# Kernel tuning notes

Measured on AMD Instinct MI355X. Metric: run time of the kernel, lower is better.

The kernel has to match this reference:

```python
"""One inference step (DEPTH layers) of a hybrid decoder whose layers run two token mixers as parallel head groups.

Per layer: h -> RMSNorm -> one combined input projection whose columns are split into
  [gated-DeltaNet q|k|v (short causal conv) | decay logits a | beta logits b | output gate z | MLA q down-proj | MLA kv down-proj + rotary key]
  group A: gated DeltaNet (8 heads, dk=dv=64), chunked delta rule for prompts, per-token recurrence for samples
  group B: multi-head latent attention (8 heads, latent 256, nope 64 + decoupled rope 32, v 64) with per-head QK RMS norm
  concat(groupA 512, groupB 512) -> one output projection -> residual
  RMSNorm -> SwiGLU FFN -> residual; per-layer input embedding p[i] projected to D_MODEL, times sigmoid gate of RMSNorm(h), added to residual.

Inputs: x_prompt (BATCH, SEQ, D_MODEL); x_sample (DEC_BATCH, DEC_SEQ, D_MODEL);
  cache_ckv (DEPTH, N_PHYS, PAGE_SIZE, KV_LORA), cache_krope (DEPTH, N_PHYS, PAGE_SIZE, MLA_ROPE) paged;
  state_gdn (DEPTH, DEC_BATCH, GDN_HEADS, GDN_DK, GDN_DV); state_conv (DEPTH, DEC_BATCH, CONV_WIDTH-1, CONV_DIM);
  page_table (DEC_BATCH, PAST_LEN // PAGE_SIZE) int32; p_prompt (DEPTH, BATCH, SEQ, 256); p_sample (DEPTH, DEC_BATCH, DEC_SEQ, 256); weights.
Output tuple:
  (y_prompt (BATCH, SEQ, D_MODEL), y_sample (DEC_BATCH, DEC_SEQ, D_MODEL),
   ckv_prompt (DEPTH, BATCH, SEQ, KV_LORA), krope_prompt (DEPTH, BATCH, SEQ, MLA_ROPE),
   gdn_state_prompt (DEPTH, BATCH, GDN_HEADS, GDN_DK, GDN_DV), conv_state_prompt (DEPTH, BATCH, CONV_WIDTH-1, CONV_DIM),
   ckv_sample (DEPTH, DEC_BATCH, DEC_SEQ, KV_LORA), krope_sample (DEPTH, DEC_BATCH, DEC_SEQ, MLA_ROPE),
   gdn_state_sample (DEPTH, DEC_BATCH, GDN_HEADS, GDN_DK, GDN_DV), conv_state_sample (DEPTH, DEC_BATCH, CONV_WIDTH-1, CONV_DIM))
"""
import math
import jax, jax.numpy as jnp
from jax import lax

D_MODEL = 1024
BATCH = 8
SEQ = 2048
DEPTH = 1
DEC_BATCH = 32
DEC_SEQ = 1
PAST_LEN = 16384
PAGE_SIZE = 128

PLE_DIM = 256
GDN_HEADS = 8
GDN_DK = 64
GDN_DV = 64
GDN_WIDTH = GDN_HEADS * GDN_DV
GDN_QK_DIM = GDN_HEADS * GDN_DK
CONV_WIDTH = 4
CONV_DIM = 2 * GDN_QK_DIM + GDN_WIDTH
GDN_CHUNK = 64
MLA_HEADS = 8
MLA_NOPE = 64
MLA_ROPE = 32
MLA_VDIM = 64
MLA_QK = MLA_NOPE + MLA_ROPE
MLA_WIDTH = MLA_HEADS * MLA_VDIM
Q_LORA = 384
KV_LORA = 256
ROPE_THETA = 10000.0
ATTN_SCALE = MLA_QK ** -0.5
Q_BLOCK = 128
MIX_WIDTH = GDN_WIDTH + MLA_WIDTH
D_FF = -(-8 * D_MODEL // (3 * 256)) * 256
IN_SPLITS = (CONV_DIM, CONV_DIM + GDN_HEADS, CONV_DIM + 2 * GDN_HEADS,
             CONV_DIM + 2 * GDN_HEADS + GDN_WIDTH,
             CONV_DIM + 2 * GDN_HEADS + GDN_WIDTH + Q_LORA)
IN_DIM = IN_SPLITS[-1] + KV_LORA + MLA_ROPE
EPS = 1e-6


def rmsnorm(x, g):
    xf = x.astype(jnp.float32)
    y = xf * lax.rsqrt(jnp.mean(xf * xf, axis=-1, keepdims=True) + EPS)
    return (y * g.astype(jnp.float32)).astype(x.dtype)


def l2norm(x):
    xf = x.astype(jnp.float32)
    return xf * lax.rsqrt(jnp.sum(xf * xf, axis=-1, keepdims=True) + EPS)


def rope_tables(pos):
    half = MLA_ROPE // 2
    inv_freq = ROPE_THETA ** (-jnp.arange(half, dtype=jnp.float32) / half)
    ang = pos.astype(jnp.float32)[:, None] * inv_freq[None, :]
    return jnp.cos(ang), jnp.sin(ang)


def apply_rope(x, cos, sin):
    extra = x.ndim - 3
    c = cos.reshape(cos.shape[:1] + (1,) * extra + cos.shape[1:])
    s = sin.reshape(sin.shape[:1] + (1,) * extra + sin.shape[1:])
    xf = x.astype(jnp.float32)
    half = MLA_ROPE // 2
    x1, x2 = xf[..., :half], xf[..., half:]
    return jnp.concatenate([x1 * c - x2 * s, x1 * s + x2 * c], axis=-1).astype(x.dtype)


def split_in(z):
    return jnp.split(z, list(IN_SPLITS), axis=-1)


def causal_conv(ext, w):
    s = ext.shape[1] - (CONV_WIDTH - 1)
    y = ext[:, 0:s] * w[0]
    for j in range(1, CONV_WIDTH):
        y = y + ext[:, j:j + s] * w[j]
    return jax.nn.silu(y)


def gdn_prep(conv_out, a, b, a_log, dt_bias):
    bsz, s, _ = conv_out.shape
    q = l2norm(conv_out[..., :GDN_QK_DIM].reshape(bsz, s, GDN_HEADS, GDN_DK)) * (GDN_DK ** -0.5)
    k = l2norm(conv_out[..., GDN_QK_DIM:2 * GDN_QK_DIM].reshape(bsz, s, GDN_HEADS, GDN_DK))
    v = conv_out[..., 2 * GDN_QK_DIM:].reshape(bsz, s, GDN_HEADS, GDN_DV).astype(jnp.float32)
    g = -jnp.exp(a_log.astype(jnp.float32)) * jax.nn.softplus(a.astype(jnp.float32) + dt_bias.astype(jnp.float32))
    beta = jax.nn.sigmoid(b.astype(jnp.float32))
    return q, k, v, g, beta


def gdn_chunked(q, k, v, g, beta):
    bsz, s, h, dk = k.shape
    dv = v.shape[-1]
    c = GDN_CHUNK
    n = s // c

    def to_chunks(t):
        return jnp.moveaxis(t.reshape((bsz, n, c, h) + t.shape[3:]), 3, 1)

    q, k, v, g, beta = [to_chunks(t) for t in (q, k, v, g, beta)]
    gc = jnp.cumsum(g, axis=-1)
    tril = jnp.tril(jnp.ones((c, c), bool))
    strict = jnp.tril(jnp.ones((c, c), bool), -1)
    decay = jnp.exp(jnp.where(tril, gc[..., :, None] - gc[..., None, :], -jnp.inf))
    kb = k * beta[..., None]
    vb = v * beta[..., None]
    a_mat = jnp.where(strict, jnp.einsum('bhncd,bhnsd->bhncs', kb, k) * decay, 0.0)
    eye = jnp.eye(c, dtype=jnp.float32)
    t_inv = lax.linalg.triangular_solve(a_mat + eye, jnp.broadcast_to(eye, a_mat.shape), left_side=True, lower=True)
    u = t_inv @ vb
    w = t_inv @ (kb * jnp.exp(gc)[..., None])
    qk = jnp.einsum('bhncd,bhnsd->bhncs', q, k) * decay
    xs = tuple(jnp.moveaxis(t, 2, 0) for t in (q, k, u, w, gc, qk))

    def step(state, inp):
        q_c, k_c, u_c, w_c, g_c, qk_c = inp
        v_new = u_c - jnp.einsum('bhcd,bhde->bhce', w_c, state)
        o = jnp.einsum('bhcd,bhde->bhce', q_c * jnp.exp(g_c)[..., None], state) + jnp.einsum('bhcs,bhse->bhce', qk_c, v_new)
        g_last = g_c[..., -1]
        state = state * jnp.exp(g_last)[..., None, None] + jnp.einsum(
            'bhcd,bhce->bhde', k_c * jnp.exp(g_last[..., None] - g_c)[..., None], v_new)
        return state, o

    s0 = jnp.zeros((bsz, h, dk, dv), jnp.float32)
    s_fin, o = lax.scan(step, s0, xs)
    o = jnp.moveaxis(o, 0, 2).reshape(bsz, h, s, dv).transpose(0, 2, 1, 3)
    return o, s_fin


def gdn_recurrent(q, k, v, g, beta, s0):
    xs = tuple(jnp.moveaxis(t, 1, 0) for t in (q, k, v, g, beta))

    def step(state, inp):
        q_t, k_t, v_t, g_t, b_t = inp
        state = state * jnp.exp(g_t)[..., None, None]
        delta = (v_t - jnp.einsum('bhd,bhde->bhe', k_t, state)) * b_t[..., None]
        state = state + jnp.einsum('bhd,bhe->bhde', k_t, delta)
        return state, jnp.einsum('bhd,bhde->bhe', q_t, state)

    s_fin, o = lax.scan(step, s0.astype(jnp.float32), xs)
    return jnp.moveaxis(o, 0, 1), s_fin


def gdn_output(o, z, g_out):
    bsz, s = o.shape[:2]
    gate = jax.nn.silu(z.astype(jnp.float32).reshape(bsz, s, GDN_HEADS, GDN_DV))
    return (rmsnorm(o, g_out) * gate).reshape(bsz, s, GDN_WIDTH)


def mla_project(qa, kva, cos, sin, g_q_a, w_q_b, g_q_nope, g_q_rope, g_kv_a, g_k_rope):
    bsz, s = qa.shape[:2]
    q = (rmsnorm(qa, g_q_a) @ w_q_b).reshape(bsz, s, MLA_HEADS, MLA_QK)
    q_nope = rmsnorm(q[..., :MLA_NOPE], g_q_nope)
    q_rope = apply_rope(rmsnorm(q[..., MLA_NOPE:], g_q_rope), cos, sin)
    c_kv = rmsnorm(kva[..., :KV_LORA], g_kv_a)
    k_rope = apply_rope(rmsnorm(kva[..., KV_LORA:], g_k_rope), cos, sin)
    return q_nope, q_rope, c_kv, k_rope


def mla_expand(c_kv, w_kv_b, g_k_nope):
    kv = (c_kv @ w_kv_b).reshape(c_kv.shape[:-1] + (MLA_HEADS, MLA_NOPE + MLA_VDIM))
    return rmsnorm(kv[..., :MLA_NOPE], g_k_nope), kv[..., MLA_NOPE:]


def mla_prompt_attention(q_nope, q_rope, k_nope, k_rope, v):
    bsz, s, h, _ = q_nope.shape
    nb = s // Q_BLOCK
    qn = jnp.moveaxis(q_nope.reshape(bsz, nb, Q_BLOCK, h, MLA_NOPE), 1, 0)
    qr = jnp.moveaxis(q_rope.reshape(bsz, nb, Q_BLOCK, h, MLA_ROPE), 1, 0)
    key_pos = jnp.arange(s)
    kn = k_nope.astype(jnp.float32)
    kr = k_rope.astype(jnp.float32)
    vf = v.astype(jnp.float32)

    def block(args):
        qn_b, qr_b, i = args
        sc = (jnp.einsum('bqhd,bkhd->bhqk', qn_b.astype(jnp.float32), kn)
              + jnp.einsum('bqhd,bkd->bhqk', qr_b.astype(jnp.float32), kr)) * ATTN_SCALE
        qpos = i * Q_BLOCK + jnp.arange(Q_BLOCK)
        sc = jnp.where(qpos[:, None] >= key_pos[None, :], sc, -jnp.inf)
        p = jax.nn.softmax(sc, axis=-1)
        return jnp.einsum('bhqk,bkhd->bqhd', p, vf)

    o = lax.map(block, (qn, qr, jnp.arange(nb)))
    return jnp.moveaxis(o, 0, 1).reshape(bsz, s, h * MLA_VDIM)


def mla_sample_attention(q_nope, q_rope, ckv_new, kr_new, ckv_pool, kr_pool, page_table, w_kv_b, g_k_nope):
    bsz, t, h, _ = q_nope.shape
    qn = q_nope.astype(jnp.float32)
    qr = q_rope.astype(jnp.float32)

    def scores(k_nope, k_rope):
        return (jnp.einsum('bqhd,bkhd->bhqk', qn, k_nope.astype(jnp.float32))
                + jnp.einsum('bqhd,bkd->bhqk', qr, k_rope.astype(jnp.float32))) * ATTN_SCALE

    kn, vv = mla_expand(ckv_new, w_kv_b, g_k_nope)
    causal = jnp.tril(jnp.ones((t, t), bool))
    sc = jnp.where(causal, scores(kn, kr_new), -jnp.inf)
    m = sc.max(axis=-1)
    p = jnp.exp(sc - m[..., None])
    l = p.sum(axis=-1)
    acc = jnp.einsum('bhqk,bkhd->bhqd', p, vv.astype(jnp.float32))

    def page_step(carry, pages):
        m, l, acc = carry
        kn_p, v_p = mla_expand(ckv_pool[pages], w_kv_b, g_k_nope)
        sc_p = scores(kn_p, kr_pool[pages])
        m_new = jnp.maximum(m, sc_p.max(axis=-1))
        alpha = jnp.exp(m - m_new)
        p_p = jnp.exp(sc_p - m_new[..., None])
        l = l * alpha + p_p.sum(axis=-1)
        acc = acc * alpha[..., None] + jnp.einsum('bhqk,bkhd->bhqd', p_p, v_p.astype(jnp.float32))
        return (m_new, l, acc), None

    (m, l, acc), _ = lax.scan(page_step, (m, l, acc), page_table.T)
    o = acc / l[..., None]
    return o.transpose(0, 2, 1, 3).reshape(bsz, t, h * MLA_VDIM)


def layer_tail(h, o_mix, p, w_o, g_ffn, w_ffn_gate, w_ffn_up, w_ffn_down, g_ple, w_ple_gate, w_ple_proj):
    h = h + o_mix.astype(h.dtype) @ w_o
    u = rmsnorm(h, g_ffn)
    h = h + (jax.nn.silu(u @ w_ffn_gate) * (u @ w_ffn_up)) @ w_ffn_down
    gate = jax.nn.sigmoid(rmsnorm(h, g_ple) @ w_ple_gate)
    return h + (p.astype(h.dtype) @ w_ple_proj) * gate


def setup_inputs(seed: int = 0) -> dict:
    key = jax.random.key(seed)
    k = jax.random.split(key, 32)

    def nrm(i, shape, scale):
        return jax.random.normal(k[i], shape, jnp.float32) * scale

    def gain(i, n):
        return 1.0 + 0.02 * jax.random.normal(k[i], (DEPTH, n), jnp.float32)

    n_pages = PAST_LEN // PAGE_SIZE
    n_used = DEC_BATCH * n_pages
    n_phys = n_used + (n_used + 3) // 4
    page_table = jax.random.permutation(k[6], n_phys)[:n_used].reshape(DEC_BATCH, n_pages).astype(jnp.int32)
    a_log = jnp.log(jax.random.uniform(k[12], (DEPTH, GDN_HEADS), jnp.float32, 1.0, 16.0))
    dt = jnp.exp(jax.random.uniform(k[13], (DEPTH, GDN_HEADS), jnp.float32, math.log(1e-3), math.log(1e-1)))
    dt_bias = dt + jnp.log(-jnp.expm1(-dt))
    return {
        'x_prompt': nrm(0, (BATCH, SEQ, D_MODEL), 1.0),
        'x_sample': nrm(1, (DEC_BATCH, DEC_SEQ, D_MODEL), 1.0),
        'cache_ckv': nrm(2, (DEPTH, n_phys, PAGE_SIZE, KV_LORA), 1.0),
        'cache_krope': nrm(3, (DEPTH, n_phys, PAGE_SIZE, MLA_ROPE), 1.0),
        'state_gdn': nrm(4, (DEPTH, DEC_BATCH, GDN_HEADS, GDN_DK, GDN_DV), 0.1),
        'state_conv': nrm(5, (DEPTH, DEC_BATCH, CONV_WIDTH - 1, CONV_DIM), 1.0),
        'page_table': page_table,
        'p_prompt': nrm(7, (DEPTH, BATCH, SEQ, PLE_DIM), 1.0),
        'p_sample': nrm(8, (DEPTH, DEC_BATCH, DEC_SEQ, PLE_DIM), 1.0),
        'g_attn': gain(9, D_MODEL),
        'w_in': nrm(10, (DEPTH, D_MODEL, IN_DIM), D_MODEL ** -0.5),
        'w_conv': nrm(11, (DEPTH, CONV_WIDTH, CONV_DIM), CONV_WIDTH ** -0.5),
        'gdn_a_log': a_log,
        'gdn_dt_bias': dt_bias,
        'g_gdn_out': gain(14, GDN_DV),
        'g_q_a': gain(15, Q_LORA),
        'w_q_b': nrm(16, (DEPTH, Q_LORA, MLA_HEADS * MLA_QK), Q_LORA ** -0.5),
        'g_q_nope': gain(17, MLA_NOPE),
        'g_q_rope': gain(18, MLA_ROPE),
        'g_kv_a': gain(19, KV_LORA),
        'g_k_rope': gain(20, MLA_ROPE),
        'w_kv_b': nrm(21, (DEPTH, KV_LORA, MLA_HEADS * (MLA_NOPE + MLA_VDIM)), KV_LORA ** -0.5),
        'g_k_nope': gain(22, MLA_NOPE),
        'w_o': nrm(23, (DEPTH, MIX_WIDTH, D_MODEL), MIX_WIDTH ** -0.5),
        'g_ffn': gain(24, D_MODEL),
        'w_ffn_gate': nrm(25, (DEPTH, D_MODEL, D_FF), D_MODEL ** -0.5),
        'w_ffn_up': nrm(26, (DEPTH, D_MODEL, D_FF), D_MODEL ** -0.5),
        'w_ffn_down': nrm(27, (DEPTH, D_FF, D_MODEL), D_FF ** -0.5),
        'g_ple': gain(28, D_MODEL),
        'w_ple_gate': nrm(29, (DEPTH, D_MODEL, D_MODEL), D_MODEL ** -0.5),
        'w_ple_proj': nrm(30, (DEPTH, PLE_DIM, D_MODEL), PLE_DIM ** -0.5),
    }


def reference(x_prompt, x_sample, cache_ckv, cache_krope, state_gdn, state_conv, page_table,
              p_prompt, p_sample, g_attn, w_in, w_conv, gdn_a_log, gdn_dt_bias, g_gdn_out,
              g_q_a, w_q_b, g_q_nope, g_q_rope, g_kv_a, g_k_rope, w_kv_b, g_k_nope, w_o,
              g_ffn, w_ffn_gate, w_ffn_up, w_ffn_down, g_ple, w_ple_gate, w_ple_proj):
    bp, seq, _ = x_prompt.shape
    bs, dec_seq, _ = x_sample.shape
    past = page_table.shape[1] * cache_ckv.shape[2]
    cos_p, sin_p = rope_tables(jnp.arange(seq))
    cos_s, sin_s = rope_tables(past + jnp.arange(dec_seq))
    hp, hs = x_prompt, x_sample
    ckv_p_l, kr_p_l, gdn_p_l, conv_p_l = [], [], [], []
    ckv_s_l, kr_s_l, gdn_s_l, conv_s_l = [], [], [], []
    for i in range(DEPTH):
        conv_in, a, b, z, qa, kva = split_in(rmsnorm(hp, g_attn[i]) @ w_in[i])
        ext = jnp.concatenate([jnp.zeros((bp, CONV_WIDTH - 1, CONV_DIM), conv_in.dtype), conv_in], axis=1)
        q, k, v, g, beta = gdn_prep(causal_conv(ext, w_conv[i]), a, b, gdn_a_log[i], gdn_dt_bias[i])
        o_g, s_fin = gdn_chunked(q, k, v, g, beta)
        o_gdn = gdn_output(o_g, z, g_gdn_out[i])
        q_nope, q_rope, ckv, kr = mla_project(qa, kva, cos_p, sin_p, g_q_a[i], w_q_b[i], g_q_nope[i],
                                              g_q_rope[i], g_kv_a[i], g_k_rope[i])
        k_nope, v_mla = mla_expand(ckv, w_kv_b[i], g_k_nope[i])
        o_mla = mla_prompt_attention(q_nope, q_rope, k_nope, kr, v_mla)
        hp = layer_tail(hp, jnp.concatenate([o_gdn, o_mla.astype(o_gdn.dtype)], axis=-1), p_prompt[i], w_o[i],
                        g_ffn[i], w_ffn_gate[i], w_ffn_up[i], w_ffn_down[i], g_ple[i], w_ple_gate[i], w_ple_proj[i])
        ckv_p_l.append(ckv)
        kr_p_l.append(kr)
        gdn_p_l.append(s_fin)
        conv_p_l.append(ext[:, -(CONV_WIDTH - 1):])
        conv_in, a, b, z, qa, kva = split_in(rmsnorm(hs, g_attn[i]) @ w_in[i])
        ext = jnp.concatenate([state_conv[i].astype(conv_in.dtype), conv_in], axis=1)
        q, k, v, g, beta = gdn_prep(causal_conv(ext, w_conv[i]), a, b, gdn_a_log[i], gdn_dt_bias[i])
        o_g, s_fin = gdn_recurrent(q, k, v, g, beta, state_gdn[i])
        o_gdn = gdn_output(o_g, z, g_gdn_out[i])
        q_nope, q_rope, ckv, kr = mla_project(qa, kva, cos_s, sin_s, g_q_a[i], w_q_b[i], g_q_nope[i],
                                              g_q_rope[i], g_kv_a[i], g_k_rope[i])
        o_mla = mla_sample_attention(q_nope, q_rope, ckv, kr, cache_ckv[i], cache_krope[i], page_table,
                                     w_kv_b[i], g_k_nope[i])
        hs = layer_tail(hs, jnp.concatenate([o_gdn, o_mla.astype(o_gdn.dtype)], axis=-1), p_sample[i], w_o[i],
                        g_ffn[i], w_ffn_gate[i], w_ffn_up[i], w_ffn_down[i], g_ple[i], w_ple_gate[i], w_ple_proj[i])
        ckv_s_l.append(ckv)
        kr_s_l.append(kr)
        gdn_s_l.append(s_fin)
        conv_s_l.append(ext[:, -(CONV_WIDTH - 1):])
    y_prompt = hp
    y_sample = hs
    ckv_prompt = jnp.stack(ckv_p_l)
    krope_prompt = jnp.stack(kr_p_l)
    gdn_state_prompt = jnp.stack(gdn_p_l)
    conv_state_prompt = jnp.stack(conv_p_l)
    ckv_sample = jnp.stack(ckv_s_l)
    krope_sample = jnp.stack(kr_s_l)
    gdn_state_sample = jnp.stack(gdn_s_l)
    conv_state_sample = jnp.stack(conv_s_l)
    return (y_prompt, y_sample, ckv_prompt, krope_prompt, gdn_state_prompt, conv_state_prompt,
            ckv_sample, krope_sample, gdn_state_sample, conv_state_sample)
```

## Files before the change

### kernel.hip

```cpp
#include <hip/hip_runtime.h>
#include <stdint.h>
#include <cstdio>
#include <hip/hip_cooperative_groups.h>
namespace cg = cooperative_groups;


__device__ __forceinline__ int otid();
#define PG8_TID() otid()
namespace pg8 {
#define PG8_LAS __attribute__((address_space(3)))
typedef unsigned short bf16_t;
typedef short bf16x8 __attribute__((ext_vector_type(8)));
typedef float f32x4 __attribute__((ext_vector_type(4)));
typedef unsigned u32x4 __attribute__((ext_vector_type(4)));
constexpr int BM = 256, BK = 64, HALF = 128, HTB = HALF * BK * 2  , STAGE_BYTES = 8 * HTB, NXCD = 8, WGM = 8;

__host__ __device__ __forceinline__ int lds_byte(int r, int c) { const int st = (r >> 4) * 2 + (c >> 5), rr = r & 15, cc = c & 31, ob = rr * 64 + cc * 2; return st * 1024 + (ob ^ (((ob >> 9) & 1) << 5)); }
__host__ __device__ __forceinline__ void stage_rc(int b, int& R, int& C) { const int st = b / 1024, sb = b % 1024, swz = sb ^ (((sb >> 9) & 1) << 5); R = (st >> 1) * 16 + swz / 64; C = (st & 1) * 32 + (swz % 64) / 2; }
__host__ __device__ __forceinline__ int perm32(int rho) { const int n = rho >> 4, i = rho & 15; return 8 * (i >> 2) + 4 * n + (i & 3); }

struct Unit { int pm, pn; };
struct Gemm { const bf16_t* A; const bf16_t* Bt; int M, N, K; };

struct StaticOrder {
    int nM, nN, nwg, G, c;
    __host__ __device__ void init(int M, int N, int G_, int c_) { nM = M / BM; nN = N / BM; nwg = nM * nN; G = G_; c = c_; }
    __host__ __device__ bool next(int i, Unit& u) const {
        const long L = (long)i * G + c; if (L >= nwg) return false;
        int wgid = (int)L; { const int q = nwg / NXCD, r = nwg % NXCD, xcd = wgid % NXCD, off = wgid / NXCD; wgid = (xcd < r ? xcd * (q + 1) : r * (q + 1) + (xcd - r) * q) + off; }
        const int nig = WGM * nN, gid = wgid / nig, fm = gid * WGM, gsz = (nM - fm) < WGM ? (nM - fm) : WGM;
        u.pm = fm + ((wgid % nig) % gsz); u.pn = (wgid % nig) / gsz; return true;
    }
    __device__ __forceinline__ void a_ready(const Unit&) const {}
    __device__ __forceinline__ void done(const Unit&) const {}
};

template <class Epi, class Sched, bool ALIGN_EPI = false, bool SP2 = false>
__device__ __forceinline__ void gemm_phase(PG8_LAS unsigned char* lds, const Gemm g, const Sched& S, const Epi& E) {
    const int tid = PG8_TID(), wid = __builtin_amdgcn_readfirstlane(tid >> 6), lane = tid & 63, wr = wid >> 2, wc = wid & 3, fr = lane & 15, fq = lane >> 4;
    const int K = g.K, nt = K / BK;
    unsigned voffA[2], voffB[2];
#pragma unroll
    for (int i = 0; i < 2; ++i) { int R, C; stage_rc(tid * 16 + i * 8192, R, C); const int Rb = Epi::PERM ? ((R & ~31) + perm32(R & 31)) : R;
        voffA[i] = (unsigned)(R * K + C) * 2u; voffB[i] = (unsigned)(Rb * K + C) * 2u; }
    const size_t kstep = (size_t)(BK * 2);
    const size_t hstep = (size_t)HALF * K * 2;
    const size_t tstep = 2 * hstep;
    const unsigned ldsw = (unsigned)wid * 1024u;
    const int aoff = lds_byte(wr * 64 + fr, fq * 8), boff = lds_byte(wc * 32 + fr, fq * 8);
#define PG8_SA(b, h) (((b) * 2 + (h)) * HTB)
#define PG8_SB(b, h) ((4 + (b) * 2 + (h)) * HTB)
#define PG8_STAGE(bufoff, gbase, voff) do { _Pragma("unroll") for (int _i = 0; _i < 2; ++_i) \
        __builtin_amdgcn_global_load_lds((const unsigned*)((const char*)(gbase) + (voff)[_i]), (PG8_LAS unsigned*)(lds + (bufoff) + ldsw + _i * 8192), 16, 0, 0); } while (0)
#define PG8_LDA(dst, b, h) do { _Pragma("unroll") for (int m = 0; m < 4; ++m) _Pragma("unroll") for (int k = 0; k < 2; ++k) dst[m][k] = *(const PG8_LAS bf16x8*)(lds + PG8_SA(b, h) + aoff + m * 2048 + k * 1024); } while (0)
#define PG8_LDB(dst, b, h) do { _Pragma("unroll") for (int n = 0; n < 2; ++n) _Pragma("unroll") for (int k = 0; k < 2; ++k) dst[n][k] = *(const PG8_LAS bf16x8*)(lds + PG8_SB(b, h) + boff + n * 2048 + k * 1024); } while (0)
#define PG8_MMA(ai, bj, At, Bt) do { __builtin_amdgcn_s_setprio(1); _Pragma("unroll") for (int m = 0; m < 4; ++m) _Pragma("unroll") for (int n = 0; n < 2; ++n) _Pragma("unroll") for (int k = 0; k < 2; ++k) \
        acc[ai][bj][m][n] = __builtin_amdgcn_mfma_f32_16x16x32_bf16(Bt[n][k], At[m][k], acc[ai][bj][m][n], 0, 0, 0); __builtin_amdgcn_s_setprio(0); } while (0)
#define PG8_WAIT_V(n) asm volatile("s_waitcnt vmcnt(" #n ")" ::: "memory")
#define PG8_WAIT_L(n) asm volatile("s_waitcnt lgkmcnt(" #n ")" ::: "memory")
#define PG8_BAR __builtin_amdgcn_s_barrier()
#define PG8_SCHED __builtin_amdgcn_sched_barrier(0)
    Unit cur, nxt; int ui = 0;
    if (!S.next(0, cur)) return;
    f32x4 acc[2][2][4][2];
#pragma unroll
    for (int a = 0; a < 2; ++a)
#pragma unroll
        for (int b = 0; b < 2; ++b)
#pragma unroll
            for (int m = 0; m < 4; ++m)
#pragma unroll
                for (int n = 0; n < 2; ++n) acc[a][b][m][n] = (f32x4){0.f, 0.f, 0.f, 0.f};
    bf16x8 At[4][2], B0[2][2], B1[2][2];
    const char* cA = (const char*)g.A + (size_t)cur.pm * tstep; const char* cB = (const char*)g.Bt + (size_t)cur.pn * tstep;
    S.a_ready(cur);
    if constexpr (SP2) {
        PG8_STAGE(PG8_SB(0, 0), cB, voffB); PG8_STAGE(PG8_SB(0, 1), cB + hstep, voffB); PG8_STAGE(PG8_SA(0, 0), cA, voffA); PG8_STAGE(PG8_SA(0, 1), cA + hstep, voffA);
        if (wr == 1) PG8_BAR;
        PG8_WAIT_V(2); PG8_BAR;
        PG8_STAGE(PG8_SB(1, 0), cB + kstep, voffB); PG8_STAGE(PG8_SA(1, 0), cA + kstep, voffA); PG8_STAGE(PG8_SB(1, 1), cB + hstep + kstep, voffB);
        PG8_WAIT_V(6); PG8_BAR;
    } else {
        PG8_STAGE(PG8_SB(0, 0), cB, voffB); PG8_STAGE(PG8_SA(0, 0), cA, voffA); PG8_STAGE(PG8_SB(0, 1), cB + hstep, voffB); PG8_STAGE(PG8_SA(0, 1), cA + hstep, voffA);
        if (wr == 1) PG8_BAR;
        PG8_WAIT_V(4); PG8_BAR;
        PG8_STAGE(PG8_SB(1, 0), cB + kstep, voffB); PG8_STAGE(PG8_SA(1, 0), cA + kstep, voffA); PG8_STAGE(PG8_SB(1, 1), cB + hstep + kstep, voffB);
        PG8_WAIT_V(6); PG8_BAR;
    }
    for (;;) {
        const bool has_next = S.next(ui + 1, nxt);
        const char* nA = has_next ? (const char*)g.A + (size_t)nxt.pm * tstep : cA; const char* nB = has_next ? (const char*)g.Bt + (size_t)nxt.pn * tstep : cB;
        for (int t = 0; t < nt; t += 2) {
            const bool last = (t == nt - 2);
            const char* a1 = cA + (size_t)(t + 1) * kstep;
            const char* a2 = last ? nA : cA + (size_t)(t + 2) * kstep; const char* b2 = last ? nB : cB + (size_t)(t + 2) * kstep;
            const char* a3 = a2 + kstep; const char* b3 = b2 + kstep;
            if (last && has_next) S.a_ready(nxt);
            if constexpr (SP2) {
            PG8_LDB(B0, 0, 0); PG8_LDB(B1, 0, 1); PG8_SCHED; PG8_LDA(At, 0, 0); PG8_STAGE(PG8_SA(1, 1), a1 + hstep, voffA);
            PG8_WAIT_V(8); PG8_WAIT_L(0); PG8_BAR; PG8_MMA(0, 0, At, B0); PG8_MMA(0, 1, At, B1); PG8_BAR; PG8_SCHED;
            PG8_LDA(At, 0, 1); PG8_STAGE(PG8_SB(0, 0), b2, voffB); PG8_STAGE(PG8_SB(0, 1), b2 + hstep, voffB); PG8_STAGE(PG8_SA(0, 0), a2, voffA);
            PG8_WAIT_V(8); PG8_WAIT_L(0); PG8_BAR; PG8_MMA(1, 0, At, B0); PG8_MMA(1, 1, At, B1); PG8_BAR; PG8_SCHED;
            PG8_LDB(B0, 1, 0); PG8_LDB(B1, 1, 1); PG8_SCHED; PG8_LDA(At, 1, 0); PG8_STAGE(PG8_SA(0, 1), a2 + hstep, voffA);
            PG8_WAIT_V(8); PG8_WAIT_L(0); PG8_BAR; PG8_MMA(0, 0, At, B0); PG8_MMA(0, 1, At, B1); PG8_BAR; PG8_SCHED;
            PG8_LDA(At, 1, 1); PG8_STAGE(PG8_SB(1, 0), b3, voffB); PG8_STAGE(PG8_SB(1, 1), b3 + hstep, voffB); PG8_STAGE(PG8_SA(1, 0), a3, voffA);
            PG8_WAIT_V(8); PG8_WAIT_L(0); PG8_BAR; PG8_MMA(1, 0, At, B0); PG8_MMA(1, 1, At, B1); PG8_BAR; PG8_SCHED;
            } else {
            PG8_LDB(B0, 0, 0); PG8_SCHED; PG8_LDA(At, 0, 0); PG8_STAGE(PG8_SA(1, 1), a1 + hstep, voffA);
            PG8_WAIT_L(8); PG8_BAR; PG8_WAIT_L(0); PG8_MMA(0, 0, At, B0); PG8_BAR; PG8_SCHED;
            PG8_LDB(B1, 0, 1); PG8_STAGE(PG8_SB(0, 0), b2, voffB);
            PG8_BAR; PG8_WAIT_L(0); PG8_MMA(0, 1, At, B1); PG8_BAR;
            PG8_LDA(At, 0, 1); PG8_STAGE(PG8_SA(0, 0), a2, voffA);
            PG8_BAR; PG8_WAIT_L(0); PG8_MMA(1, 0, At, B0); PG8_BAR; PG8_SCHED;
            PG8_STAGE(PG8_SB(0, 1), b2 + hstep, voffB);
            PG8_WAIT_V(6); PG8_BAR; PG8_MMA(1, 1, At, B1); PG8_BAR;
            PG8_LDB(B0, 1, 0); PG8_SCHED; PG8_LDA(At, 1, 0); PG8_STAGE(PG8_SA(0, 1), a2 + hstep, voffA);
            PG8_WAIT_L(8); PG8_BAR; PG8_WAIT_L(0); PG8_MMA(0, 0, At, B0); PG8_BAR; PG8_SCHED;
            PG8_LDB(B1, 1, 1); PG8_STAGE(PG8_SB(1, 0), b3, voffB);
            PG8_BAR; PG8_WAIT_L(0); PG8_MMA(0, 1, At, B1); PG8_BAR;
            PG8_LDA(At, 1, 1); PG8_STAGE(PG8_SA(1, 0), a3, voffA);
            PG8_BAR; PG8_WAIT_L(0); PG8_MMA(1, 0, At, B0); PG8_BAR; PG8_SCHED;
            PG8_STAGE(PG8_SB(1, 1), b3 + hstep, voffB);
            PG8_WAIT_V(6); PG8_BAR; PG8_MMA(1, 1, At, B1); PG8_BAR;
            }
        }
        if constexpr (ALIGN_EPI) { if (wr == 0) PG8_BAR; }
        if constexpr (!Epi::AFTER_DRAIN) { E(acc, cur, wr, wc, fr, fq); S.done(cur); }
        if (!has_next) break;
#pragma unroll
        for (int a = 0; a < 2; ++a)
#pragma unroll
            for (int b = 0; b < 2; ++b)
#pragma unroll
                for (int m = 0; m < 4; ++m)
#pragma unroll
                    for (int n = 0; n < 2; ++n) acc[a][b][m][n] = (f32x4){0.f, 0.f, 0.f, 0.f};
        cur = nxt; cA = nA; cB = nB; ++ui;
        if constexpr (ALIGN_EPI) { if (wr == 1) PG8_BAR; }
    }
    PG8_WAIT_V(0);
    if constexpr (!ALIGN_EPI) { if (wr == 0) PG8_BAR; }
    PG8_BAR;
    if constexpr (Epi::AFTER_DRAIN) { E.fused(acc, cur, wr, wc, fr, fq, lds, wid, lane); S.done(cur); }
#undef PG8_SA
#undef PG8_SB
#undef PG8_STAGE
#undef PG8_LDA
#undef PG8_LDB
#undef PG8_MMA
#undef PG8_WAIT_V
#undef PG8_WAIT_L
#undef PG8_BAR
#undef PG8_SCHED
}
}

#define WTAB_OFF 155392
extern __shared__ __attribute__((aligned(16))) unsigned char lds_raw[];
__device__ __forceinline__ int hw_slot() { return (int)(__builtin_amdgcn_s_getreg((5 << 11) | 4) & 63u); }
__device__ __forceinline__ void otid_init() { const int t = threadIdx.x; if ((t & 63) == 0) ((__attribute__((address_space(3))) int*)(__attribute__((address_space(3))) void*)(lds_raw + WTAB_OFF))[hw_slot()] = t >> 6; }
__device__ __forceinline__ int otid() {
    const int w = __builtin_amdgcn_readfirstlane(((const __attribute__((address_space(3))) int*)(__attribute__((address_space(3))) void*)(lds_raw + WTAB_OFF))[hw_slot()]);
    int l; asm volatile("v_mbcnt_lo_u32_b32 %0, -1, 0\n\tv_mbcnt_hi_u32_b32 %0, -1, %0" : "=v"(l));
    return (w << 6) + l;
}
using pg8::bf16_t; using pg8::bf16x8; using pg8::f32x4; using pg8::u32x4;
#define LAS __attribute__((address_space(3)))

#define DMODEL 1024
#define NPT 16384
#define NST 32
#define NTOK 16416
#define MPAD 16640
#define SEQ 2048
#define ZW 2816
#define OFF_A 1536
#define OFF_B 1544
#define OFF_Z 1552
#define OFF_QA 2064
#define OFF_KVA 2448
#define OFF_KR 2704
#define DFF 2816
#define PAST 16384
#define NPAGES 128
#define EPSV 1e-6f

#define O_YP 0
#define O_YS (O_YP + 16777216)
#define O_CKVP (O_YS + 32768)
#define O_KRP (O_CKVP + 4194304)
#define O_GSP (O_KRP + 524288)
#define O_CSP (O_GSP + 262144)
#define O_CKVS (O_CSP + 36864)
#define O_KRS (O_CKVS + 8192)
#define O_GSS (O_KRS + 1024)
#define O_CSS (O_GSS + 1048576)

__device__ __forceinline__ bf16_t f2bf(float f) { unsigned u = __float_as_uint(f); return (bf16_t)((u + 0x7fffu + ((u >> 16) & 1u)) >> 16); }
__device__ __forceinline__ float bf2f(bf16_t b) { return __uint_as_float(((unsigned)b) << 16); }
template <int CTRL> __device__ __forceinline__ float dpp_mov(float x) { return __uint_as_float((unsigned)__builtin_amdgcn_update_dpp((int)__float_as_uint(x), (int)__float_as_uint(x), CTRL, 0xF, 0xF, true)); }
__device__ __forceinline__ float add_x16(float x) { auto r = __builtin_amdgcn_permlane16_swap(__float_as_uint(x), __float_as_uint(x), false, false); return __uint_as_float(r[0]) + __uint_as_float(r[1]); }
__device__ __forceinline__ float add_x32(float x) { auto r = __builtin_amdgcn_permlane32_swap(__float_as_uint(x), __float_as_uint(x), false, false); return __uint_as_float(r[0]) + __uint_as_float(r[1]); }
__device__ __forceinline__ float max_x32(float x) { auto r = __builtin_amdgcn_permlane32_swap(__float_as_uint(x), __float_as_uint(x), false, false); return fmaxf(__uint_as_float(r[0]), __uint_as_float(r[1])); }
__device__ __forceinline__ float sum8(float x) { x += dpp_mov<0xB1>(x); x += dpp_mov<0x4E>(x); x += dpp_mov<0x141>(x); return x; }
__device__ __forceinline__ float sum16(float x) { x = sum8(x); x += dpp_mov<0x140>(x); return x; }
__device__ __forceinline__ float max16(float x) { x = fmaxf(x, dpp_mov<0xB1>(x)); x = fmaxf(x, dpp_mov<0x4E>(x)); x = fmaxf(x, dpp_mov<0x141>(x)); x = fmaxf(x, dpp_mov<0x140>(x)); return x; }
__device__ __forceinline__ float wave_sum(float v) { return add_x32(add_x16(sum16(v))); }
__device__ __forceinline__ float sigmoidf_(float x) { return __builtin_amdgcn_rcpf(1.f + __builtin_amdgcn_exp2f(-1.44269504f * x)); }
__device__ __forceinline__ float siluf_(float x) { return x * __builtin_amdgcn_rcpf(1.f + __builtin_amdgcn_exp2f(-1.44269504f * x)); }


#define WSYNC() do { __builtin_amdgcn_fence(__ATOMIC_ACQ_REL, "wavefront"); __builtin_amdgcn_wave_barrier(); } while (0)
#define NTHR 512
#define NWAVE 8

typedef float f32x2_t __attribute__((ext_vector_type(2)));
typedef __bf16 bf16x2_t __attribute__((ext_vector_type(2)));
__device__ __forceinline__ unsigned cvtpk(float lo, float hi) { f32x2_t v = {lo, hi}; bf16x2_t r = __builtin_convertvector(v, bf16x2_t); return __builtin_bit_cast(unsigned, r); }
__device__ __forceinline__ void bf8_to_f32(const bf16x8& v, float* o) {
#pragma unroll
    for (int e = 0; e < 8; ++e) o[e] = __uint_as_float(((unsigned)(unsigned short)v[e]) << 16);
}
__device__ __forceinline__ bf16x8 f32_to_bf8(const float* x) {
    u32x4 w; w.x = cvtpk(x[0], x[1]); w.y = cvtpk(x[2], x[3]); w.z = cvtpk(x[4], x[5]); w.w = cvtpk(x[6], x[7]);
    return __builtin_bit_cast(bf16x8, w);
}
__device__ __forceinline__ unsigned pk2bf(float lo, float hi) { return (unsigned)f2bf(lo) | ((unsigned)f2bf(hi) << 16); }

__device__ __forceinline__ void wt_item(const float* __restrict__ W, int ldw, int col0, int nvalid, bf16_t* __restrict__ WT, int ldt, int nrow0, int k0, float* scr, int lane) {
    WSYNC();
#pragma unroll 8
    for (int i = 0; i < 32; ++i) { const int kk = 2 * i + (lane >> 5), n = lane & 31; scr[kk * 33 + n] = n < nvalid ? W[(size_t)(k0 + kk) * ldw + col0 + n] : 0.f; }
    WSYNC();
    const int c = lane & 7;
#pragma unroll
    for (int j = 0; j < 4; ++j) { const int n = (lane >> 3) + 8 * j; const float* sp = scr + (8 * c) * 33 + n;
        u32x4 o; o.x = cvtpk(sp[0], sp[33]); o.y = cvtpk(sp[2 * 33], sp[3 * 33]); o.z = cvtpk(sp[4 * 33], sp[5 * 33]); o.w = cvtpk(sp[6 * 33], sp[7 * 33]);
        *(u32x4*)(WT + (size_t)(nrow0 + n) * ldt + k0 + 8 * c) = o; }
}

__device__ __forceinline__ void rms1024_row(const float* __restrict__ src, const float* __restrict__ g, bf16_t* __restrict__ o, bool zero, int lane) {
    if (zero) { for (int j = 0; j < 4; ++j) { ushort4 z = {0, 0, 0, 0}; *(ushort4*)(o + lane * 4 + 256 * j) = z; } return; }
    float4 v[4]; float ss = 0.f;
#pragma unroll
    for (int j = 0; j < 4; ++j) { v[j] = *(const float4*)(src + lane * 4 + 256 * j); ss += v[j].x * v[j].x + v[j].y * v[j].y + v[j].z * v[j].z + v[j].w * v[j].w; }
    ss = wave_sum(ss);
    const float rs = rsqrtf(ss * (1.f / 1024.f) + EPSV);
#pragma unroll
    for (int j = 0; j < 4; ++j) {
        const float4 gg = *(const float4*)(g + lane * 4 + 256 * j);
        ushort4 w; w.x = f2bf(v[j].x * rs * gg.x); w.y = f2bf(v[j].y * rs * gg.y); w.z = f2bf(v[j].z * rs * gg.z); w.w = f2bf(v[j].w * rs * gg.w);
        *(ushort4*)(o + lane * 4 + 256 * j) = w;
    }
}

__device__ __forceinline__ void rms1024_row_b(const bf16_t* __restrict__ src, const float* __restrict__ g, bf16_t* __restrict__ o, bool zero, int lane) {
    if (zero) { for (int j = 0; j < 2; ++j) { const u32x4 z = {0u, 0u, 0u, 0u}; *(u32x4*)(o + lane * 8 + 512 * j) = z; } return; }
    float v[2][8]; float ss = 0.f;
#pragma unroll
    for (int j = 0; j < 2; ++j) { bf8_to_f32(*(const bf16x8*)(src + lane * 8 + 512 * j), v[j]);
#pragma unroll
        for (int e = 0; e < 8; ++e) ss += v[j][e] * v[j][e]; }
    ss = wave_sum(ss);
    const float rs = rsqrtf(ss * (1.f / 1024.f) + EPSV);
#pragma unroll
    for (int j = 0; j < 2; ++j) {
        const float4 g0 = *(const float4*)(g + lane * 8 + 512 * j), g1 = *(const float4*)(g + lane * 8 + 512 * j + 4);
        float t[8] = {v[j][0] * rs * g0.x, v[j][1] * rs * g0.y, v[j][2] * rs * g0.z, v[j][3] * rs * g0.w, v[j][4] * rs * g1.x, v[j][5] * rs * g1.y, v[j][6] * rs * g1.z, v[j][7] * rs * g1.w};
        *(bf16x8*)(o + lane * 8 + 512 * j) = f32_to_bf8(t);
    }
}

struct ABf16 { const bf16_t* p; int lda; __device__ __forceinline__ bf16x8 load(int m, int k) const { return *(const bf16x8*)(p + (size_t)m * lda + k); } };
template <bool SWIGLU, class Epi>
__device__ __forceinline__ void gemm_sample_rows(const bf16_t* __restrict__ A, int lda, const bf16_t* __restrict__ Bt, int K, int N, const Epi& epi, char*  , int bid, int nb, int first = -1) {
    const int tid = otid(), lane = tid & 63, wid = tid >> 6, i16 = lane & 15, q4 = lane >> 4;
    for (int u = first >= 0 ? (bid - first + nb) % nb : nb - 1 - bid; u < N / 256; u += nb) {
        const int n0 = u * 256;
        const int c0 = SWIGLU ? n0 + 16 * wid : n0 + 32 * wid, c1 = SWIGLU ? n0 + 128 + 16 * wid : n0 + 32 * wid + 16;
        const bf16_t* a0p = A + (size_t)(NPT + i16) * lda + 8 * q4; const bf16_t* a1p = a0p + (size_t)16 * lda;
        const bf16_t* b0p = Bt + (size_t)(c0 + i16) * K + 8 * q4; const bf16_t* b1p = Bt + (size_t)(c1 + i16) * K + 8 * q4;
        f32x4 acc[2][2];
#pragma unroll
        for (int i = 0; i < 2; ++i)
#pragma unroll
            for (int j = 0; j < 2; ++j) acc[i][j] = (f32x4){0.f, 0.f, 0.f, 0.f};
#pragma unroll 4
        for (int k0 = 0; k0 < K; k0 += 32) {
            const bf16x8 a0 = *(const bf16x8*)(a0p + k0), a1 = *(const bf16x8*)(a1p + k0), b0 = *(const bf16x8*)(b0p + k0), b1 = *(const bf16x8*)(b1p + k0);
            acc[0][0] = __builtin_amdgcn_mfma_f32_16x16x32_bf16(a0, b0, acc[0][0], 0, 0, 0); acc[0][1] = __builtin_amdgcn_mfma_f32_16x16x32_bf16(a0, b1, acc[0][1], 0, 0, 0);
            acc[1][0] = __builtin_amdgcn_mfma_f32_16x16x32_bf16(a1, b0, acc[1][0], 0, 0, 0); acc[1][1] = __builtin_amdgcn_mfma_f32_16x16x32_bf16(a1, b1, acc[1][1], 0, 0, 0);
        }
#pragma unroll
        for (int i = 0; i < 2; ++i)
#pragma unroll
            for (int r = 0; r < 4; ++r) {
                const int m = NPT + 16 * i + 4 * q4 + r;
                if constexpr (SWIGLU) epi(m, (n0 >> 1) + 16 * wid + i16, siluf_(acc[i][0][r]) * acc[i][1][r]);
                else { epi(m, c0 + i16, acc[i][0][r]); epi(m, c1 + i16, acc[i][1][r]); }
            }
    }
}
template <bool SWIGLU, class Epi, int NJ = 4>
__device__ __forceinline__ void gemm_sample_rows_ks(const bf16_t* __restrict__ A, int lda, const bf16_t* __restrict__ Bt, int K, int N, const Epi& epi, char* smem, int bid, int nb) {
    const int tid = otid(), lane = tid & 63, wid = tid >> 6, i16 = lane & 15, q4 = lane >> 4;
    static_assert(!SWIGLU || NJ == 4, "swiglu units are 64 rows wide");
    const int nunits = N / (16 * NJ), ksl = K >> 3;
    f32x4* red = (f32x4*)smem;
    for (int u = nb - 1 - bid; u < nunits; u += nb) {
        int brow[NJ];
#pragma unroll
        for (int j = 0; j < NJ; ++j) brow[j] = SWIGLU ? ((32 * u) >> 7) * 256 + ((32 * u) & 127) + 128 * (j >> 1) + 16 * (j & 1) + i16 : 16 * NJ * u + 16 * j + i16;
        const bf16_t* a0p = A + (size_t)(NPT + i16) * lda + wid * ksl + 8 * q4; const bf16_t* a1p = a0p + (size_t)16 * lda;
        f32x4 acc[2][NJ];
#pragma unroll
        for (int i = 0; i < 2; ++i)
#pragma unroll
            for (int j = 0; j < NJ; ++j) acc[i][j] = (f32x4){0.f, 0.f, 0.f, 0.f};
        for (int k0 = 0; k0 < ksl; k0 += 32) {
            const bf16x8 a0 = *(const bf16x8*)(a0p + k0), a1 = *(const bf16x8*)(a1p + k0);
            bf16x8 b[NJ];
#pragma unroll
            for (int j = 0; j < NJ; ++j) b[j] = *(const bf16x8*)(Bt + (size_t)brow[j] * K + wid * ksl + 8 * q4 + k0);
#pragma unroll
            for (int j = 0; j < NJ; ++j) { acc[0][j] = __builtin_amdgcn_mfma_f32_16x16x32_bf16(a0, b[j], acc[0][j], 0, 0, 0); acc[1][j] = __builtin_amdgcn_mfma_f32_16x16x32_bf16(a1, b[j], acc[1][j], 0, 0, 0); }
        }
        __syncthreads();
#pragma unroll
        for (int i = 0; i < 2; ++i)
#pragma unroll
            for (int j = 0; j < NJ; ++j) red[(wid * 2 * NJ + i * NJ + j) * 64 + lane] = acc[i][j];
        __syncthreads();
        if constexpr (SWIGLU) {
            if (tid < 256) {
                const int t4 = tid >> 6, i = t4 >> 1, jg = t4 & 1, l = tid & 63;
                f32x4 g = red[(i * 4 + jg) * 64 + l], up = red[(i * 4 + jg + 2) * 64 + l];
#pragma unroll
                for (int w = 1; w < 8; ++w) { g = g + red[(w * 8 + i * 4 + jg) * 64 + l]; up = up + red[(w * 8 + i * 4 + jg + 2) * 64 + l]; }
#pragma unroll
                for (int r = 0; r < 4; ++r) epi(NPT + 16 * i + 4 * (l >> 4) + r, 32 * u + 16 * jg + (l & 15), siluf_(g[r]) * up[r]);
            }
        } else {
            const int t8 = tid >> 6, l = tid & 63, i = t8 / NJ, j = t8 % NJ;
            if (t8 < 2 * NJ) {
                f32x4 v = red[t8 * 64 + l];
#pragma unroll
                for (int w = 1; w < 8; ++w) v = v + red[(w * 2 * NJ + t8) * 64 + l];
#pragma unroll
                for (int r = 0; r < 4; ++r) epi(NPT + 16 * i + 4 * (l >> 4) + r, 16 * NJ * u + 16 * j + (l & 15), v[r]);
            }
        }
    }
    __syncthreads();
}
struct EwF32 { float* C; int ldc; __device__ __forceinline__ void operator()(int m, int n, float v) const { C[(size_t)m * ldc + n] = v; } };
struct EwBf16 { bf16_t* C; int ldc; __device__ __forceinline__ void operator()(int m, int n, float v) const { C[(size_t)m * ldc + n] = f2bf(v); } };
struct EwResX { const float* xs; bf16_t* C; __device__ __forceinline__ void operator()(int m, int n, float v) const { C[(size_t)m * 1024 + n] = f2bf(xs[(size_t)(m - NPT) * 1024 + n] + v); } };
struct EwResH { const bf16_t* H; bf16_t* C; __device__ __forceinline__ void operator()(int m, int n, float v) const { C[(size_t)m * 1024 + n] = f2bf(bf2f(H[(size_t)m * 1024 + n]) + v); } };
struct EwPle { const bf16_t* H2; const bf16_t* PP; float* out;
    __device__ __forceinline__ void operator()(int m, int n, float v) const { out[O_YS + (size_t)(m - NPT) * 1024 + n] = bf2f(H2[(size_t)m * 1024 + n]) + bf2f(PP[(size_t)m * 1024 + n]) * sigmoidf_(v); } };

struct PgBf16 {
    static constexpr bool PERM = true, AFTER_DRAIN = false; bf16_t* O; int ldc;
    __device__ __forceinline__ void operator()(const f32x4 (&acc)[2][2][4][2], const pg8::Unit& u, int wr, int wc, int fr, int fq) const {
#pragma unroll
        for (int ai = 0; ai < 2; ++ai)
#pragma unroll
            for (int m = 0; m < 4; ++m) { bf16_t* rowp = O + (size_t)(u.pm * 256 + ai * 128 + wr * 64 + m * 16 + fr) * ldc + u.pn * 256 + wc * 32 + 8 * fq;
#pragma unroll
                for (int bj = 0; bj < 2; ++bj) { const f32x4 v0 = acc[ai][bj][m][0], v1 = acc[ai][bj][m][1]; u32x4 w; w.x = pk2bf(v0[0], v0[1]); w.y = pk2bf(v0[2], v0[3]); w.z = pk2bf(v1[0], v1[1]); w.w = pk2bf(v1[2], v1[3]); *(u32x4*)(rowp + bj * 128) = w; } }
    }
};
struct PgF32 {
    static constexpr bool PERM = false, AFTER_DRAIN = false; float* O; int ldc;
    __device__ __forceinline__ void operator()(const f32x4 (&acc)[2][2][4][2], const pg8::Unit& u, int wr, int wc, int fr, int fq) const {
#pragma unroll
        for (int ai = 0; ai < 2; ++ai)
#pragma unroll
            for (int m = 0; m < 4; ++m) { float* rowp = O + (size_t)(u.pm * 256 + ai * 128 + wr * 64 + m * 16 + fr) * ldc + u.pn * 256 + wc * 32 + 4 * fq;
#pragma unroll
                for (int bj = 0; bj < 2; ++bj)
#pragma unroll
                    for (int n = 0; n < 2; ++n) *(f32x4*)(rowp + bj * 128 + n * 16) = acc[ai][bj][m][n]; }
    }
};
struct PgSwiglu {
    static constexpr bool PERM = true, AFTER_DRAIN = false; bf16_t* Hd;
    __device__ __forceinline__ void operator()(const f32x4 (&acc)[2][2][4][2], const pg8::Unit& u, int wr, int wc, int fr, int fq) const {
#pragma unroll
        for (int ai = 0; ai < 2; ++ai)
#pragma unroll
            for (int m = 0; m < 4; ++m) { bf16_t* rowp = Hd + (size_t)(u.pm * 256 + ai * 128 + wr * 64 + m * 16 + fr) * DFF + u.pn * 128 + wc * 32 + 8 * fq;
                float h[8];
#pragma unroll
                for (int n = 0; n < 2; ++n)
#pragma unroll
                    for (int i = 0; i < 4; ++i) h[n * 4 + i] = siluf_(acc[ai][0][m][n][i]) * acc[ai][1][m][n][i];
                u32x4 w; w.x = pk2bf(h[0], h[1]); w.y = pk2bf(h[2], h[3]); w.z = pk2bf(h[4], h[5]); w.w = pk2bf(h[6], h[7]); *(u32x4*)rowp = w; }
    }
};
struct PgResXB {
    static constexpr bool PERM = true, AFTER_DRAIN = false; const float* R; bf16_t* O;
    __device__ __forceinline__ void operator()(const f32x4 (&acc)[2][2][4][2], const pg8::Unit& u, int wr, int wc, int fr, int fq) const {
#pragma unroll
        for (int ai = 0; ai < 2; ++ai)
#pragma unroll
            for (int m = 0; m < 4; ++m) { const size_t off = (size_t)(u.pm * 256 + ai * 128 + wr * 64 + m * 16 + fr) * 1024 + u.pn * 256 + wc * 32 + 8 * fq;
#pragma unroll
                for (int bj = 0; bj < 2; ++bj) { const f32x4 r0 = *(const f32x4*)(R + off + bj * 128), r1 = *(const f32x4*)(R + off + bj * 128 + 4), v0 = r0 + acc[ai][bj][m][0], v1 = r1 + acc[ai][bj][m][1];
                    u32x4 w; w.x = cvtpk(v0[0], v0[1]); w.y = cvtpk(v0[2], v0[3]); w.z = cvtpk(v1[0], v1[1]); w.w = cvtpk(v1[2], v1[3]); *(u32x4*)(O + off + bj * 128) = w; } }
    }
};
struct PgResBB {
    static constexpr bool PERM = true, AFTER_DRAIN = false; const bf16_t* R; bf16_t* O;
    __device__ __forceinline__ void operator()(const f32x4 (&acc)[2][2][4][2], const pg8::Unit& u, int wr, int wc, int fr, int fq) const {
#pragma unroll
        for (int ai = 0; ai < 2; ++ai)
#pragma unroll
            for (int m = 0; m < 4; ++m) { const size_t off = (size_t)(u.pm * 256 + ai * 128 + wr * 64 + m * 16 + fr) * 1024 + u.pn * 256 + wc * 32 + 8 * fq;
#pragma unroll
                for (int bj = 0; bj < 2; ++bj) { float r[8]; bf8_to_f32(*(const bf16x8*)(R + off + bj * 128), r); const f32x4 a0 = acc[ai][bj][m][0], a1 = acc[ai][bj][m][1];
                    u32x4 w; w.x = cvtpk(r[0] + a0[0], r[1] + a0[1]); w.y = cvtpk(r[2] + a0[2], r[3] + a0[3]); w.z = cvtpk(r[4] + a1[0], r[5] + a1[1]); w.w = cvtpk(r[6] + a1[2], r[7] + a1[3]); *(u32x4*)(O + off + bj * 128) = w; } }
    }
};
struct PgPleB {
    static constexpr bool PERM = true, AFTER_DRAIN = false; const bf16_t* H2; const bf16_t* PP; float* out;
    __device__ __forceinline__ void operator()(const f32x4 (&acc)[2][2][4][2], const pg8::Unit& u, int wr, int wc, int fr, int fq) const {
#pragma unroll
        for (int ai = 0; ai < 2; ++ai)
#pragma unroll
            for (int m = 0; m < 4; ++m) { const size_t off = (size_t)(u.pm * 256 + ai * 128 + wr * 64 + m * 16 + fr) * 1024 + u.pn * 256 + wc * 32 + 8 * fq;
#pragma unroll
                for (int bj = 0; bj < 2; ++bj) { float h[8], pp[8]; bf8_to_f32(*(const bf16x8*)(H2 + off + bj * 128), h); bf8_to_f32(*(const bf16x8*)(PP + off + bj * 128), pp);
                    const f32x4 a0 = acc[ai][bj][m][0], a1 = acc[ai][bj][m][1]; f32x4 y0, y1;
#pragma unroll
                    for (int i = 0; i < 4; ++i) { y0[i] = h[i] + pp[i] * sigmoidf_(a0[i]); y1[i] = h[4 + i] + pp[4 + i] * sigmoidf_(a1[i]); }
                    *(f32x4*)(out + O_YP + off + bj * 128) = y0; *(f32x4*)(out + O_YP + off + bj * 128 + 4) = y1; } }
    }
};
template <class Epi>
__device__ __forceinline__ void pg_gemm(LAS unsigned char* lds, const bf16_t* A, const bf16_t* Bt, int M, int N, int K, const Epi& E, int glow = 0) {
    pg8::Gemm g{A, Bt, M, N, K}; pg8::StaticOrder S;
    if (glow > 0) { if ((int)blockIdx.x >= glow) return; S.init(M, N, glow, (int)blockIdx.x); }
    else S.init(M, N, (int)gridDim.x, (int)blockIdx.x);
    pg8::gemm_phase<Epi, pg8::StaticOrder, true, true>(lds, g, S, E);
}

constexpr size_t WOF_WinT = 0ull;
constexpr size_t WOF_WqbT = 5767168ull;
constexpr size_t WOF_WkvT = 6356992ull;
constexpr size_t WOF_WknT = 6881280ull;
constexpr size_t WOF_WoT = 7143424ull;
constexpr size_t WOF_WguT = 9240576ull;
constexpr size_t WOF_WdT = 20774912ull;
constexpr size_t WOF_WpgT = 26542080ull;
constexpr size_t WOF_WppT = 28639232ull;
constexpr size_t WOF_xn = 29163520ull;
constexpr size_t WOF_pb = 63242240ull;
constexpr size_t WOF_Z = 71761920ull;
constexpr size_t WOF_qkv = 165478400ull;
constexpr size_t WOF_ropecs = 216596480ull;
constexpr size_t WOF_gg = 216858880ull;
constexpr size_t WOF_bb = 217391360ull;
constexpr size_t WOF_goraw = 217923840ull;
constexpr size_t WOF_gUT = 252002560ull;
constexpr size_t WOF_ggam = 285556992ull;
constexpr size_t WOF_gWn = 285565184ull;
constexpr size_t WOF_gQg = 302342400ull;
constexpr size_t WOF_gQK = 319119616ull;
constexpr size_t WOF_gKd = 335896832ull;
constexpr size_t WOF_qan = 352674048ull;
constexpr size_t WOF_ckvb = 365453568ull;
constexpr size_t WOF_krf = 373973248ull;
constexpr size_t WOF_Q = 376103168ull;
constexpr size_t WOF_qh = 427221248ull;
constexpr size_t WOF_KV = 478339328ull;
constexpr size_t WOF_kh = 546496768ull;
constexpr size_t WOF_omix = 580575488ull;
constexpr size_t WOF_KN = 614654208ull;
constexpr size_t WOF_SC = 1151525120ull;
constexpr size_t WOF_part = 1168302336ull;
constexpr size_t WOF_H = 1170432256ull;
constexpr size_t WOF_un = 1238589696ull;
constexpr size_t WOF_G = 1272668416ull;
constexpr size_t WOF_hid = 1273028864ull;
constexpr size_t WOF_H2 = 1366745344ull;
constexpr size_t WOF_un2 = 1434902784ull;
constexpr size_t WOF_PP = 1468981504ull;
constexpr size_t WOF_qraw = 1537138944ull;
constexpr size_t WOF_kvraw = 1562304768ull;
constexpr size_t WOF_krb = 1595859200ull;
constexpr size_t WOF_ctl = 1596907776ull;
constexpr size_t WS_TOTAL = 1596924160ull;
struct MK {
    const float *x_prompt, *x_sample, *cache_ckv, *cache_krope, *state_gdn, *state_conv; const int* page_table; const float *p_prompt, *p_sample;
    const float *g_attn, *w_in, *w_conv, *a_log, *dt_bias, *g_gdn_out, *g_q_a, *w_q_b, *g_q_nope, *g_q_rope, *g_kv_a, *g_k_rope, *w_kv_b, *g_k_nope, *w_o, *g_ffn, *w_gate, *w_up, *w_down, *g_ple, *w_ple_gate, *w_ple_proj;
    float* out; char* ws;
    __device__ __forceinline__ unsigned* ctl() const { return (unsigned*)(ws + WOF_ctl); }
    __device__ __forceinline__ bf16_t* WinT() const { return (bf16_t*)(ws + WOF_WinT); }
    __device__ __forceinline__ bf16_t* WqbT() const { return (bf16_t*)(ws + WOF_WqbT); }
    __device__ __forceinline__ bf16_t* WkvT() const { return (bf16_t*)(ws + WOF_WkvT); }
    __device__ __forceinline__ bf16_t* WknT() const { return (bf16_t*)(ws + WOF_WknT); }
    __device__ __forceinline__ bf16_t* WoT() const { return (bf16_t*)(ws + WOF_WoT); }
    __device__ __forceinline__ bf16_t* WguT() const { return (bf16_t*)(ws + WOF_WguT); }
    __device__ __forceinline__ bf16_t* WdT() const { return (bf16_t*)(ws + WOF_WdT); }
    __device__ __forceinline__ bf16_t* WpgT() const { return (bf16_t*)(ws + WOF_WpgT); }
    __device__ __forceinline__ bf16_t* WppT() const { return (bf16_t*)(ws + WOF_WppT); }
    __device__ __forceinline__ bf16_t* xn() const { return (bf16_t*)(ws + WOF_xn); }
    __device__ __forceinline__ bf16_t* pb() const { return (bf16_t*)(ws + WOF_pb); }
    __device__ __forceinline__ bf16_t* Z() const { return (bf16_t*)(ws + WOF_Z); }
    __device__ __forceinline__ bf16_t* qkv() const { return (bf16_t*)(ws + WOF_qkv); }
    __device__ __forceinline__ float* ropecs() const { return (float*)(ws + WOF_ropecs); }
    __device__ __forceinline__ float* gg() const { return (float*)(ws + WOF_gg); }
    __device__ __forceinline__ float* bb() const { return (float*)(ws + WOF_bb); }
    __device__ __forceinline__ float* goraw() const { return (float*)(ws + WOF_goraw); }
    __device__ __forceinline__ float* gUT() const { return (float*)(ws + WOF_gUT); }
    __device__ __forceinline__ float* ggam() const { return (float*)(ws + WOF_ggam); }
    __device__ __forceinline__ bf16_t* gWn() const { return (bf16_t*)(ws + WOF_gWn); }
    __device__ __forceinline__ bf16_t* gQg() const { return (bf16_t*)(ws + WOF_gQg); }
    __device__ __forceinline__ bf16_t* gQK() const { return (bf16_t*)(ws + WOF_gQK); }
    __device__ __forceinline__ bf16_t* gKd() const { return (bf16_t*)(ws + WOF_gKd); }
    __device__ __forceinline__ bf16_t* qan() const { return (bf16_t*)(ws + WOF_qan); }
    __device__ __forceinline__ bf16_t* ckvb() const { return (bf16_t*)(ws + WOF_ckvb); }
    __device__ __forceinline__ float* krf() const { return (float*)(ws + WOF_krf); }
    __device__ __forceinline__ float* Q() const { return (float*)(ws + WOF_Q); }
    __device__ __forceinline__ float* qh() const { return (float*)(ws + WOF_qh); }
    __device__ __forceinline__ float* KV() const { return (float*)(ws + WOF_KV); }
    __device__ __forceinline__ float* kh() const { return (float*)(ws + WOF_kh); }
    __device__ __forceinline__ bf16_t* omix() const { return (bf16_t*)(ws + WOF_omix); }
    __device__ __forceinline__ bf16_t* KN() const { return (bf16_t*)(ws + WOF_KN); }
    __device__ __forceinline__ float* SC() const { return (float*)(ws + WOF_SC); }
    __device__ __forceinline__ float* part() const { return (float*)(ws + WOF_part); }
    __device__ __forceinline__ bf16_t* H() const { return (bf16_t*)(ws + WOF_H); }
    __device__ __forceinline__ bf16_t* un() const { return (bf16_t*)(ws + WOF_un); }
    __device__ __forceinline__ float* G() const { return (float*)(ws + WOF_G); }
    __device__ __forceinline__ bf16_t* hid() const { return (bf16_t*)(ws + WOF_hid); }
    __device__ __forceinline__ bf16_t* H2() const { return (bf16_t*)(ws + WOF_H2); }
    __device__ __forceinline__ bf16_t* un2() const { return (bf16_t*)(ws + WOF_un2); }
    __device__ __forceinline__ bf16_t* PP() const { return (bf16_t*)(ws + WOF_PP); }
    __device__ __forceinline__ bf16_t* qraw() const { return (bf16_t*)(ws + WOF_qraw); }
    __device__ __forceinline__ bf16_t* kvraw() const { return (bf16_t*)(ws + WOF_kvraw); }
    __device__ __forceinline__ bf16_t* krb() const { return (bf16_t*)(ws + WOF_krb); }
};

__device__ __forceinline__ float fast_sigmoid(float x) { return __builtin_amdgcn_rcpf(1.f + __builtin_amdgcn_exp2f(-1.44269504f * x)); }
struct PinTok { bf16x8 qa, cv, kr; float ab; };
struct PinGain { float gqa[8], gkv[8], gkr[8], dtb, alog; };
__device__ __forceinline__ PinTok pin_load(const MK& a, int row, int lane) {
    const bf16_t* z = a.Z() + (size_t)row * ZW; PinTok t; const bf16x8 zz = {0, 0, 0, 0, 0, 0, 0, 0};
    t.qa = lane < 48 ? *(const bf16x8*)(z + OFF_QA + 8 * lane) : zz; t.cv = lane < 32 ? *(const bf16x8*)(z + OFF_KVA + 8 * lane) : zz;
    t.kr = (lane >= 32 && lane < 36) ? *(const bf16x8*)(z + OFF_KR + 8 * (lane - 32)) : zz; t.ab = lane < 16 ? bf2f(z[OFF_A + lane]) : 0.f; return t;
}
__device__ __forceinline__ void post_in_token(const MK& a, int row, int lane, const float* wcs, const bf16x8 (&w0)[3], const bf16x8 (&w1)[3], const bf16x8 (&w2)[3], const bf16x8 (&wcur)[3], const PinTok& tk, const PinGain& gn) {
    const bool samp = row >= NPT;
    const int b = samp ? row - NPT : row >> 11, t = samp ? 0 : row & 2047, hd = lane >> 3;
    float y[24];
#pragma unroll
    for (int c3 = 0; c3 < 3; ++c3) {
        float p0[8], p1[8], p2[8], cu[8];
        bf8_to_f32(w0[c3], p0); bf8_to_f32(w1[c3], p1); bf8_to_f32(w2[c3], p2); bf8_to_f32(wcur[c3], cu);
        const float* wp = wcs + 512 * c3 + 8 * lane;
        const float4 a0 = *(const float4*)wp, a1 = *(const float4*)(wp + 4), b0 = *(const float4*)(wp + 1536), b1 = *(const float4*)(wp + 1540);
        const float4 c0 = *(const float4*)(wp + 3072), c1 = *(const float4*)(wp + 3076), d0 = *(const float4*)(wp + 4608), d1 = *(const float4*)(wp + 4612);
        const float k0[8] = {a0.x, a0.y, a0.z, a0.w, a1.x, a1.y, a1.z, a1.w}, k1[8] = {b0.x, b0.y, b0.z, b0.w, b1.x, b1.y, b1.z, b1.w};
        const float k2[8] = {c0.x, c0.y, c0.z, c0.w, c1.x, c1.y, c1.z, c1.w}, k3[8] = {d0.x, d0.y, d0.z, d0.w, d1.x, d1.y, d1.z, d1.w};
#pragma unroll
        for (int e = 0; e < 8; ++e) { const int c = 8 * c3 + e; const float v = k0[e] * p0[e] + k1[e] * p1[e] + k2[e] * p2[e] + k3[e] * cu[e]; y[c] = v * fast_sigmoid(v); }
        __builtin_amdgcn_sched_barrier(0);
    }
    float sq = 0.f, sk = 0.f;
#pragma unroll
    for (int e = 0; e < 8; ++e) { sq += y[e] * y[e]; sk += y[8 + e] * y[8 + e]; }
    sq = sum8(sq); sk = sum8(sk);
    const float rq = rsqrtf(sq + EPSV) * 0.125f, rk = rsqrtf(sk + EPSV);
#pragma unroll
    for (int e = 0; e < 8; ++e) { y[e] *= rq; y[8 + e] *= rk; }
    bf16_t* qo = a.qkv() + (size_t)row * 1536 + 8 * lane;
    *(bf16x8*)qo = f32_to_bf8(y); *(bf16x8*)(qo + 512) = f32_to_bf8(y + 8); *(bf16x8*)(qo + 1024) = f32_to_bf8(y + 16);
    if (!samp && t >= SEQ - 3) {
        float* cso = a.out + O_CSP + ((size_t)b * 3 + (t - (SEQ - 3))) * 1536 + 8 * lane;
#pragma unroll
        for (int j = 0; j < 3; ++j) { float cu[8]; bf8_to_f32(wcur[j], cu); *(float4*)(cso + 512 * j) = (float4){cu[0], cu[1], cu[2], cu[3]}; *(float4*)(cso + 512 * j + 4) = (float4){cu[4], cu[5], cu[6], cu[7]}; }
    }
    if (lane < 16) {
        const float v = tk.ab;
        if (lane < 8) { const float xx = v + gn.dtb; const float sp = xx > 20.f ? xx : 0.69314718f * __builtin_amdgcn_logf(1.f + __builtin_amdgcn_exp2f(1.44269504f * xx)); a.gg()[(size_t)row * 8 + lane] = -gn.alog * sp; }
        else a.bb()[(size_t)row * 8 + lane - 8] = sigmoidf_(v);
    }
    __builtin_amdgcn_sched_barrier(0);
    float qa[8], cv[8], kr[8];
    bf8_to_f32(tk.qa, qa); bf8_to_f32(tk.cv, cv); bf8_to_f32(tk.kr, kr);
    float s1 = 0.f, s2 = 0.f, s3 = 0.f;
#pragma unroll
    for (int e = 0; e < 8; ++e) { s1 += qa[e] * qa[e]; s2 += cv[e] * cv[e]; s3 += kr[e] * kr[e]; }
    s1 = wave_sum(s1); s2 = wave_sum(s2); s3 = wave_sum(s3);
    const float r1 = rsqrtf(s1 * (1.f / 384.f) + EPSV), r2 = rsqrtf(s2 * (1.f / 256.f) + EPSV), r3 = rsqrtf(s3 * (1.f / 32.f) + EPSV);
    if (lane < 48) {
        float o[8];
#pragma unroll
        for (int e = 0; e < 8; ++e) o[e] = qa[e] * r1 * gn.gqa[e];
        *(bf16x8*)(a.qan() + (size_t)row * 384 + 8 * lane) = f32_to_bf8(o);
    }
    if (lane < 32) {
        float o[8];
#pragma unroll
        for (int e = 0; e < 8; ++e) o[e] = cv[e] * r2 * gn.gkv[e];
        *(bf16x8*)(a.ckvb() + (size_t)row * 256 + 8 * lane) = f32_to_bf8(o);
        float* co = samp ? a.out + O_CKVS + (size_t)b * 256 + 8 * lane : a.out + O_CKVP + (size_t)row * 256 + 8 * lane;
        *(float4*)co = (float4){o[0], o[1], o[2], o[3]}; *(float4*)(co + 4) = (float4){o[4], o[5], o[6], o[7]};
    }
    __builtin_amdgcn_sched_barrier(0);
    {
        const int c4 = (lane - 32) & 3;
        float xn[8], ot[8];
#pragma unroll
        for (int e = 0; e < 8; ++e) xn[e] = kr[e] * r3 * gn.gkr[e];
#pragma unroll
        for (int e = 0; e < 8; ++e) ot[e] = dpp_mov<0x4E>(xn[e]);
        if (lane >= 32 && lane < 36) {
            const float* tb = a.ropecs() + (size_t)(samp ? 2048 : t) * 32 + ((8 * c4) & 15);
            const float4 c0 = *(const float4*)tb, c1 = *(const float4*)(tb + 4), s0 = *(const float4*)(tb + 16), s1 = *(const float4*)(tb + 20);
            const float csv[8] = {c0.x, c0.y, c0.z, c0.w, c1.x, c1.y, c1.z, c1.w}, snv[8] = {s0.x, s0.y, s0.z, s0.w, s1.x, s1.y, s1.z, s1.w};
            float o[8];
#pragma unroll
            for (int e = 0; e < 8; ++e) o[e] = c4 < 2 ? xn[e] * csv[e] - ot[e] * snv[e] : ot[e] * snv[e] + xn[e] * csv[e];
            float* kf_ = a.krf() + (size_t)row * 32 + 8 * c4; *(float4*)kf_ = (float4){o[0], o[1], o[2], o[3]}; *(float4*)(kf_ + 4) = (float4){o[4], o[5], o[6], o[7]};
            float* ko = samp ? a.out + O_KRS + (size_t)b * 32 + 8 * c4 : a.out + O_KRP + (size_t)row * 32 + 8 * c4;
            *(float4*)ko = (float4){o[0], o[1], o[2], o[3]}; *(float4*)(ko + 4) = (float4){o[4], o[5], o[6], o[7]};
            if (!samp) *(bf16x8*)(a.krb() + (size_t)row * 32 + 8 * c4) = f32_to_bf8(o);
        }
    }
    (void)hd;
}
__device__ __forceinline__ void post_in_run(const MK& a, int run, int lane_in, const float* wcs) {
    int lane = lane_in; asm volatile("" : "+v"(lane));
    PinGain gn;
    {
        const int lq = lane < 48 ? lane : 0, lk = lane < 32 ? lane : 0, c4 = (lane - 32) & 3;
#pragma unroll
        for (int e = 0; e < 8; ++e) { gn.gqa[e] = a.g_q_a[8 * lq + e]; gn.gkv[e] = a.g_kv_a[8 * lk + e]; gn.gkr[e] = a.g_k_rope[8 * c4 + e]; }
        gn.dtb = a.dt_bias[lane & 7]; gn.alog = expf(a.a_log[lane & 7]);
    }
    if (run < NPT / 8) {
        const int row0 = run * 8, t0 = row0 & 2047;
        bf16x8 w0[3], w1[3], w2[3], wcur[3];
#pragma unroll
        for (int c3 = 0; c3 < 3; ++c3) {
            const bf16x8 zz = {0, 0, 0, 0, 0, 0, 0, 0}; w0[c3] = zz; w1[c3] = zz; w2[c3] = zz;
            if (t0 > 0) { const bf16_t* zp = a.Z() + (size_t)(row0 - 3) * ZW + 512 * c3 + 8 * lane; w0[c3] = *(const bf16x8*)zp; w1[c3] = *(const bf16x8*)(zp + ZW); w2[c3] = *(const bf16x8*)(zp + 2 * ZW); }
        }
        bf16x8 wnext[3]; PinTok tk, tkn;
#pragma unroll
        for (int c3 = 0; c3 < 3; ++c3) wnext[c3] = *(const bf16x8*)(a.Z() + (size_t)row0 * ZW + 512 * c3 + 8 * lane);
        tkn = pin_load(a, row0, lane);
#pragma unroll 1
        for (int k = 0; k < 8; ++k) {
            const int row = row0 + k;
#pragma unroll
            for (int c3 = 0; c3 < 3; ++c3) wcur[c3] = wnext[c3];
            tk = tkn;
            if (k < 7) {
#pragma unroll
                for (int c3 = 0; c3 < 3; ++c3) wnext[c3] = *(const bf16x8*)(a.Z() + (size_t)(row + 1) * ZW + 512 * c3 + 8 * lane);
                tkn = pin_load(a, row + 1, lane);
            }
            post_in_token(a, row, lane, wcs, w0, w1, w2, wcur, tk, gn);
#pragma unroll
            for (int c3 = 0; c3 < 3; ++c3) { w0[c3] = w1[c3]; w1[c3] = w2[c3]; w2[c3] = wcur[c3]; }
        }
    } else {
        {
            const int bsm = run - NPT / 8, row = NPT + bsm;
            bf16x8 w0[3], w1[3], w2[3], wcur[3];
#pragma unroll
            for (int c3 = 0; c3 < 3; ++c3) {
                const float* sp = a.state_conv + (size_t)bsm * 3 * 1536 + 512 * c3 + 8 * lane;
                float* cso = a.out + O_CSS + (size_t)bsm * 3 * 1536 + 512 * c3 + 8 * lane;
                float t0_[8], t1_[8], t2_[8], tc_[8];
#pragma unroll
                for (int e = 0; e < 8; ++e) { t0_[e] = sp[e]; t1_[e] = sp[1536 + e]; t2_[e] = sp[2 * 1536 + e]; }
                wcur[c3] = *(const bf16x8*)(a.Z() + (size_t)row * ZW + 512 * c3 + 8 * lane); bf8_to_f32(wcur[c3], tc_);
#pragma unroll
                for (int e = 0; e < 8; ++e) { cso[e] = t1_[e]; cso[1536 + e] = t2_[e]; cso[2 * 1536 + e] = tc_[e]; }
                w0[c3] = f32_to_bf8(t0_); w1[c3] = f32_to_bf8(t1_); w2[c3] = f32_to_bf8(t2_);
            }
            post_in_token(a, row, lane, wcs, w0, w1, w2, wcur, pin_load(a, row, lane), gn);
        }
    }
}

__device__ __forceinline__ void post_q_item(const MK& a, int idx, int lane) {
    const int row = idx >> 3, h = idx & 7;
    const float* q = a.Q() + (size_t)row * 768 + h * 96;
    float* o = a.qh() + ((size_t)row * 8 + h) * 96;
    const float v = q[lane];
    const float ss = wave_sum(v * v);
    o[lane] = v * rsqrtf(ss * (1.f / 64.f) + EPSV) * a.g_q_nope[lane];
    const float r = lane < 32 ? q[64 + lane] : 0.f;
    const float s2 = wave_sum(r * r);
    const float xn = lane < 32 ? r * rsqrtf(s2 * (1.f / 32.f) + EPSV) * a.g_q_rope[lane] : 0.f;
    const float other = __shfl_xor(xn, 16);
    const int i = lane & 15;
    const float* tb = a.ropecs() + (size_t)(row >= NPT ? 2048 : (row & 2047)) * 32;
    const float cs = tb[i], sn = tb[16 + i];
    const float ov = lane < 16 ? xn * cs - other * sn : other * sn + xn * cs;
    if (lane < 32) o[64 + lane] = ov;
}
__device__ __forceinline__ void post_kv_item(const MK& a, int idx, int lane) {
    const int row = idx >> 3, h = idx & 7;
    const float v = a.KV()[(size_t)row * 1024 + h * 128 + lane];
    const float ss = wave_sum(v * v);
    const float kn = v * rsqrtf(ss * (1.f / 64.f) + EPSV) * a.g_k_nope[lane];
    a.kh()[((size_t)row * 8 + h) * 64 + lane] = kn;
}

typedef float f32x16 __attribute__((ext_vector_type(16)));
typedef short s16x4 __attribute__((ext_vector_type(4)));
#define KST 104
#define VST 72
#define ATT_BUF (64 * KST * 2 + 64 * VST * 2)
__device__ __forceinline__ int crow32(int r, int hi) { return (r & 3) + 8 * (r >> 2) + 4 * hi; }
__device__ __forceinline__ s16x4 tr_read(const bf16_t* p) { return __builtin_bit_cast(s16x4, __builtin_amdgcn_ds_read_tr16_b64_v4i16((LAS s16x4*)(LAS void*)(unsigned)(size_t)p)); }
__device__ __forceinline__ bf16x8 pack8(const f32x16& x, int s) {
    u32x4 w; w.x = cvtpk(x[8 * s], x[8 * s + 1]); w.y = cvtpk(x[8 * s + 2], x[8 * s + 3]); w.z = cvtpk(x[8 * s + 4], x[8 * s + 5]); w.w = cvtpk(x[8 * s + 6], x[8 * s + 7]);
    return __builtin_bit_cast(bf16x8, w);
}
__device__ __forceinline__ void attn_block(const MK& a, int b, int h, int qb, char* smem) {
    const int tid = otid(), lane = tid & 63, wid = tid >> 6, r32 = lane & 31, hi = lane >> 5;
    const int qrow = qb * 256 + wid * 32 + r32;
    const int wq0 = qb * 256 + wid * 32;
    bf16x8 qf[6];
    {
        const float SCL = 0.14724445f;
        const bf16_t* Qg = a.qraw() + ((size_t)b * SEQ + qrow) * 768 + h * 96 + 8 * hi;
        float qv[6][8];
#pragma unroll
        for (int ds = 0; ds < 6; ++ds) bf8_to_f32(*(const bf16x8*)(Qg + 16 * ds), qv[ds]);
        float sn_ = 0.f, sr_ = 0.f;
#pragma unroll
        for (int j = 0; j < 8; ++j) { sn_ += qv[0][j] * qv[0][j] + qv[1][j] * qv[1][j] + qv[2][j] * qv[2][j] + qv[3][j] * qv[3][j]; sr_ += qv[4][j] * qv[4][j] + qv[5][j] * qv[5][j]; }
        sn_ = add_x32(sn_); sr_ = add_x32(sr_);
        const float rsn = rsqrtf(sn_ * (1.f / 64.f) + EPSV) * SCL, rsr = rsqrtf(sr_ * (1.f / 32.f) + EPSV);
#pragma unroll
        for (int ds = 0; ds < 4; ++ds) {
            float o[8];
#pragma unroll
            for (int j = 0; j < 8; ++j) o[j] = qv[ds][j] * rsn * a.g_q_nope[16 * ds + 8 * hi + j];
            qf[ds] = f32_to_bf8(o);
        }
        const float* tb = a.ropecs() + (size_t)qrow * 32 + 8 * hi;
        float o4[8], o5[8];
#pragma unroll
        for (int j = 0; j < 8; ++j) {
            const float x1 = qv[4][j] * rsr * a.g_q_rope[8 * hi + j], x2 = qv[5][j] * rsr * a.g_q_rope[16 + 8 * hi + j], cs = tb[j], sn = tb[16 + j];
            o4[j] = (x1 * cs - x2 * sn) * SCL; o5[j] = (x1 * sn + x2 * cs) * SCL;
        }
        qf[4] = f32_to_bf8(o4); qf[5] = f32_to_bf8(o5);
    }
    f32x16 o0, o1;
#pragma unroll
    for (int r = 0; r < 16; ++r) { o0[r] = 0.f; o1[r] = 0.f; }
    float m = 0.f, l = 0.f;
    f32x16 negm;
#pragma unroll
    for (int r = 0; r < 16; ++r) negm[r] = 0.f;
    const int nt = qb * 4 + 4;
    const int vr = tid >> 3, vc = tid & 7, rr_ = (tid >> 2) & 63, rc = tid & 3;
    const bf16_t* KVg = a.kvraw() + (size_t)b * SEQ * 1024 + h * 128 + (size_t)vr * 1024 + vc * 8;
    const bf16_t* KRg = a.krb() + (size_t)b * SEQ * 32 + (size_t)rr_ * 32 + rc * 8;
    float gk[8];
#pragma unroll
    for (int j = 0; j < 8; ++j) gk[j] = a.g_k_nope[8 * vc + j];
    bf16x8 kr0, kr1, vr0;
#define ATT_LOAD(tt) do { kr0 = *(const bf16x8*)(KVg + (size_t)(tt) * 64 * 1024); vr0 = *(const bf16x8*)(KVg + (size_t)(tt) * 64 * 1024 + 64); if (tid < 256) kr1 = *(const bf16x8*)(KRg + (size_t)(tt) * 64 * 32); } while (0)
#define ATT_STORE(buf) do { bf16_t* Ks_ = (bf16_t*)(smem + (buf) * ATT_BUF); bf16_t* Vs_ = Ks_ + 64 * KST; \
        float x_[8]; bf8_to_f32(kr0, x_); float ss_ = 0.f; _Pragma("unroll") for (int j = 0; j < 8; ++j) ss_ += x_[j] * x_[j]; \
        ss_ = sum8(ss_); const float rs_ = rsqrtf(ss_ * (1.f / 64.f) + EPSV); \
        _Pragma("unroll") for (int j = 0; j < 8; ++j) x_[j] *= rs_ * gk[j]; \
        *(bf16x8*)(Ks_ + vr * KST + vc * 8) = f32_to_bf8(x_); *(bf16x8*)(Vs_ + vr * VST + vc * 8) = vr0; \
        if (tid < 256) *(bf16x8*)(Ks_ + rr_ * KST + 64 + rc * 8) = kr1; } while (0)
    ATT_LOAD(0);
    __syncthreads();
    ATT_STORE(0);
    __syncthreads();
    const int i16 = lane & 15, qq = i16 >> 2, pp = i16 & 3, g1 = (lane >> 4) & 1;
    for (int t = 0; t < nt; ++t) {
        const bf16_t* Ks = (const bf16_t*)(smem + (t & 1) * ATT_BUF); const bf16_t* Vs = Ks + 64 * KST;
        if (t + 1 < nt) ATT_LOAD(t + 1);
        if (64 * t <= wq0 + 31) {
            f32x16 p0, p1;
#pragma unroll
            for (int ds = 0; ds < 6; ++ds) {
                const bf16x8 k0 = *(const bf16x8*)(Ks + r32 * KST + 16 * ds + 8 * hi);
                const bf16x8 k1 = *(const bf16x8*)(Ks + (32 + r32) * KST + 16 * ds + 8 * hi);
                if (ds == 0) { p0 = __builtin_amdgcn_mfma_f32_32x32x16_bf16(k0, qf[ds], negm, 0, 0, 0); p1 = __builtin_amdgcn_mfma_f32_32x32x16_bf16(k1, qf[ds], negm, 0, 0, 0); }
                else { p0 = __builtin_amdgcn_mfma_f32_32x32x16_bf16(k0, qf[ds], p0, 0, 0, 0); p1 = __builtin_amdgcn_mfma_f32_32x32x16_bf16(k1, qf[ds], p1, 0, 0, 0); }
            }
            if (64 * t + 63 > wq0) {
#pragma unroll
                for (int r = 0; r < 16; ++r) { const int kv = 64 * t + crow32(r, hi); if (kv > qrow) p0[r] = -INFINITY; if (kv + 32 > qrow) p1[r] = -INFINITY; }
            }
            float mx = fmaxf(p0[0], p1[0]);
#pragma unroll
            for (int r = 1; r < 16; ++r) mx = fmaxf(mx, fmaxf(p0[r], p1[r]));
            mx = max_x32(mx);
            const float delta = t == 0 ? mx : fmaxf(mx, 0.f);
            if (__any(delta != 0.f)) {
                m += delta;
                const float f = t == 0 ? 1.f : __builtin_amdgcn_exp2f(-delta);
#pragma unroll
                for (int r = 0; r < 16; ++r) { p0[r] -= delta; p1[r] -= delta; negm[r] = -m; o0[r] *= f; o1[r] *= f; }
                l *= f;
            }
            float rs = 0.f;
#pragma unroll
            for (int r = 0; r < 16; ++r) { p0[r] = __builtin_amdgcn_exp2f(p0[r]); p1[r] = __builtin_amdgcn_exp2f(p1[r]); rs += p0[r] + p1[r]; }
            l += rs;
            bf16x8 pf[4];
            pf[0] = pack8(p0, 0); pf[1] = pack8(p0, 1); pf[2] = pack8(p1, 0); pf[3] = pack8(p1, 1);
#pragma unroll
            for (int ks = 0; ks < 4; ++ks) {
                const bf16_t* vb0 = Vs + (16 * ks + 4 * hi + qq) * VST + 16 * g1 + 4 * pp;
                const s16x4 a0 = tr_read(vb0), a1 = tr_read(vb0 + 8 * VST);
                const s16x4 c0 = tr_read(vb0 + 32), c1 = tr_read(vb0 + 8 * VST + 32);
                const bf16x8 va = __builtin_shufflevector(a0, a1, 0, 1, 2, 3, 4, 5, 6, 7);
                const bf16x8 vc_ = __builtin_shufflevector(c0, c1, 0, 1, 2, 3, 4, 5, 6, 7);
                o0 = __builtin_amdgcn_mfma_f32_32x32x16_bf16(va, pf[ks], o0, 0, 0, 0);
                o1 = __builtin_amdgcn_mfma_f32_32x32x16_bf16(vc_, pf[ks], o1, 0, 0, 0);
            }
        }
        if (t + 1 < nt) ATT_STORE((t + 1) & 1);
        __syncthreads();
    }
    l = add_x32(l);
    const float il = 1.f / l;
    bf16_t* op = a.omix() + ((size_t)b * SEQ + qrow) * 1024 + 512 + h * 64;
#pragma unroll
    for (int g = 0; g < 4; ++g) {
        uint2 w0, w1;
        w0.x = pk2bf(o0[4 * g] * il, o0[4 * g + 1] * il); w0.y = pk2bf(o0[4 * g + 2] * il, o0[4 * g + 3] * il);
        w1.x = pk2bf(o1[4 * g] * il, o1[4 * g + 1] * il); w1.y = pk2bf(o1[4 * g + 2] * il, o1[4 * g + 3] * il);
        *(uint2*)(op + 8 * g + 4 * hi) = w0;
        *(uint2*)(op + 32 + 8 * g + 4 * hi) = w1;
    }
#undef ATT_LOAD
#undef ATT_STORE
}

__device__ __forceinline__ void gdn_unit(const MK& a, int b, int h, int dvg, const float* s0, float* sout, int row0, int T, int lane, char* wsm) {
    float (*sq)[64] = (float (*)[64])wsm;
    float (*sk)[64] = (float (*)[64])(wsm + 4096);
    float (*sv)[8] = (float (*)[8])(wsm + 8192);
    float* sg = (float*)(wsm + 8704);
    float* sb = (float*)(wsm + 8768);
    const int e = lane & 7, ko = lane >> 3, col = dvg * 8 + e;
    float S[8];
#pragma unroll
    for (int d = 0; d < 8; ++d) S[d] = s0 ? s0[(((size_t)b * 8 + h) * 64 + ko * 8 + d) * 64 + col] : 0.f;
    const size_t rbase = (size_t)row0 + (size_t)b * T;
    float pq[16], pk[16], pv0, pv1, pgb;
    {
        const int nt = T < 16 ? T : 16;
#pragma unroll
        for (int j = 0; j < 16; ++j) { const bool ok = j < nt; const size_t r = rbase + (ok ? j : 0); pq[j] = ok ? bf2f(a.qkv()[r * 1536 + h * 64 + lane]) : 0.f; pk[j] = ok ? bf2f(a.qkv()[r * 1536 + 512 + h * 64 + lane]) : 0.f; }
        { const int j0 = lane >> 3, j1 = j0 + 8; pv0 = j0 < nt ? bf2f(a.qkv()[(rbase + j0) * 1536 + 1024 + h * 64 + dvg * 8 + (lane & 7)]) : 0.f; pv1 = j1 < nt ? bf2f(a.qkv()[(rbase + j1) * 1536 + 1024 + h * 64 + dvg * 8 + (lane & 7)]) : 0.f; }
        { const int j = lane & 15; pgb = j < nt ? (lane < 16 ? a.gg()[(rbase + j) * 8 + h] : a.bb()[(rbase + j) * 8 + h]) : 0.f; }
    }
    for (int t0 = 0; t0 < T; t0 += 16) {
        const int nt = (T - t0) < 16 ? (T - t0) : 16;
        WSYNC();
#pragma unroll
        for (int j = 0; j < 16; ++j) { sq[j][lane] = pq[j]; sk[j][lane] = pk[j]; }
        sv[lane >> 3][lane & 7] = pv0; sv[(lane >> 3) + 8][lane & 7] = pv1;
        if (lane < 16) sg[lane] = expf(pgb); else if (lane < 32) sb[lane - 16] = pgb;
        WSYNC();
        if (t0 + 16 < T) {
            const size_t rb = rbase + t0 + 16;
#pragma unroll
            for (int j = 0; j < 16; ++j) { pq[j] = bf2f(a.qkv()[(rb + j) * 1536 + h * 64 + lane]); pk[j] = bf2f(a.qkv()[(rb + j) * 1536 + 512 + h * 64 + lane]); }
            pv0 = bf2f(a.qkv()[(rb + (lane >> 3)) * 1536 + 1024 + h * 64 + dvg * 8 + (lane & 7)]); pv1 = bf2f(a.qkv()[(rb + (lane >> 3) + 8) * 1536 + 1024 + h * 64 + dvg * 8 + (lane & 7)]);
            pgb = lane < 16 ? a.gg()[(rb + (lane & 15)) * 8 + h] : a.bb()[(rb + (lane & 15)) * 8 + h];
        }
        for (int j = 0; j < nt; ++j) {
            const float dec = sg[j], be = sb[j], v = sv[j][e];
            const float4 k0 = *(const float4*)&sk[j][ko * 8], k1 = *(const float4*)&sk[j][ko * 8 + 4];
            const float4 q0 = *(const float4*)&sq[j][ko * 8], q1 = *(const float4*)&sq[j][ko * 8 + 4];
            const float kk[8] = {k0.x, k0.y, k0.z, k0.w, k1.x, k1.y, k1.z, k1.w};
            const float qq[8] = {q0.x, q0.y, q0.z, q0.w, q1.x, q1.y, q1.z, q1.w};
            float ks = 0.f;
#pragma unroll
            for (int d = 0; d < 8; ++d) { S[d] *= dec; ks += kk[d] * S[d]; }
            ks += __shfl_xor(ks, 8); ks += __shfl_xor(ks, 16); ks += __shfl_xor(ks, 32);
            const float delta = (v - ks) * be;
            float ov = 0.f;
#pragma unroll
            for (int d = 0; d < 8; ++d) { S[d] += kk[d] * delta; ov += qq[d] * S[d]; }
            ov += __shfl_xor(ov, 8); ov += __shfl_xor(ov, 16); ov += __shfl_xor(ov, 32);
            if (ko == 0) a.goraw()[(rbase + t0 + j) * 512 + h * 64 + col] = ov;
        }
    }
#pragma unroll
    for (int d = 0; d < 8; ++d) sout[(((size_t)b * 8 + h) * 64 + ko * 8 + d) * 64 + col] = S[d];
}
__device__ __forceinline__ int pi_pos(int k) { return (k & 32) + 8 * ((k >> 2) & 3) + 4 * ((k >> 4) & 1) + (k & 3); }
#define GDN_WLDS 17408
__device__ __forceinline__ void gdn_prep_unit(const MK& a, int u, int lane_in, char* wsm) {
    int lane = lane_in; asm volatile("" : "+v"(lane));
    u = __builtin_amdgcn_readfirstlane(u);
    const int bh = u >> 5, n = u & 31, b = bh >> 3, h = bh & 7, i16 = lane & 15, q4 = lane >> 4;
    const size_t row0 = (size_t)b * SEQ + n * 64;
    float* AT = (float*)wsm; float* GC = (float*)(wsm + 16384); float* BT = GC + 64;
    const bf16_t* qbase = a.qkv() + row0 * 1536 + h * 64; const bf16_t* kbase = qbase + 512; const bf16_t* vbase = qbase + 1024;
    float g = a.gg()[(row0 + lane) * 8 + h];
    const float be_l = a.bb()[(row0 + lane) * 8 + h];
#pragma unroll
    for (int o = 1; o < 64; o <<= 1) { const float t = __shfl_up(g, o); if (lane >= o) g += t; }
    WSYNC();
    GC[lane] = g; BT[lane] = be_l;
    WSYNC();
    const float gl = GC[63];
    float* EG = BT + 64; float* ED = EG + 64;
    EG[lane] = expf(g); ED[lane] = expf(gl - g);
    WSYNC();
    bf16x8 kf[4][2], qf[4][2];
#pragma unroll
    for (int mt = 0; mt < 4; ++mt)
#pragma unroll
        for (int ks = 0; ks < 2; ++ks) {
            const int off = (16 * mt + i16) * 1536 + 32 * ks + 8 * q4;
            kf[mt][ks] = *(const bf16x8*)(kbase + off); qf[mt][ks] = *(const bf16x8*)(qbase + off);
        }
    char* QKg = (char*)(a.gQK() + (size_t)u * 4096);
    unsigned qoff[2][4];
#pragma unroll
    for (int r = 0; r < 4; ++r) { qoff[0][r] = (unsigned)((4 * q4 + r) * 128 + 16 * ((i16 >> 2) ^ r) + 2 * (i16 & 3) + 64 * (q4 & 1)); qoff[1][r] = qoff[0][r] ^ 64u; }
#pragma unroll
    for (int mt = 0; mt < 4; ++mt) {
        const float4 gci4 = *(const float4*)(GC + 16 * mt + 4 * q4), bti4 = *(const float4*)(BT + 16 * mt + 4 * q4);
        const float gci[4] = {gci4.x, gci4.y, gci4.z, gci4.w}, bti[4] = {bti4.x, bti4.y, bti4.z, bti4.w};
#pragma unroll
        for (int nt = 0; nt < 4; ++nt) {
            if (nt <= mt) {
                f32x4 d1 = {0.f, 0.f, 0.f, 0.f}, d2 = {0.f, 0.f, 0.f, 0.f};
#pragma unroll
                for (int ks = 0; ks < 2; ++ks) {
                    d1 = __builtin_amdgcn_mfma_f32_16x16x32_bf16(kf[mt][ks], kf[nt][ks], d1, 0, 0, 0);
                    d2 = __builtin_amdgcn_mfma_f32_16x16x32_bf16(qf[mt][ks], kf[nt][ks], d2, 0, 0, 0);
                }
                const float gcj = GC[16 * nt + i16];
#pragma unroll
                for (int r = 0; r < 4; ++r) {
                    const float dec = __builtin_amdgcn_exp2f(1.44269504f * (gci[r] - gcj));
                    float av = bti[r] * d1[r] * dec, qv = d2[r] * dec;
                    if (nt == mt) { av = (4 * q4 + r > i16) ? av : 0.f; qv = (4 * q4 + r >= i16) ? qv : 0.f; }
                    AT[(16 * mt + 4 * q4 + r) * 64 + 16 * nt + i16] = av;
                    *(bf16_t*)(QKg + 2048 * mt + qoff[nt >> 1][r] + 8 * (nt & 1)) = f2bf(qv);
                }
            } else {
#pragma unroll
                for (int r = 0; r < 4; ++r) *(bf16_t*)(QKg + 2048 * mt + qoff[nt >> 1][r] + 8 * (nt & 1)) = 0;
            }
        }
    }
    {
        bf16_t* Qgg = a.gQg() + (size_t)u * 4096;
#pragma unroll
        for (int mt = 0; mt < 4; ++mt) {
            const int i = 16 * mt + i16; const float e = EG[i];
#pragma unroll
            for (int ks = 0; ks < 2; ++ks) {
                float x[8]; bf8_to_f32(qf[mt][ks], x);
                uint2 w0, w1; w0.x = cvtpk(x[0] * e, x[1] * e); w0.y = cvtpk(x[2] * e, x[3] * e); w1.x = cvtpk(x[4] * e, x[5] * e); w1.y = cvtpk(x[6] * e, x[7] * e);
                const int p0 = 32 * ks + 16 * (q4 & 1) + 4 * (q4 >> 1);
                *(uint2*)(Qgg + i * 64 + (((p0 >> 3) ^ (i & 7)) << 3) + (p0 & 7)) = w0; *(uint2*)(Qgg + i * 64 + ((((p0 >> 3) + 1) ^ (i & 7)) << 3) + (p0 & 7)) = w1;
            }
        }
    }
    WSYNC();
    __builtin_amdgcn_sched_barrier(0);
    {
        const float* Nb = AT + (16 * q4) * 64 + 16 * q4;
        float t[16];
#pragma unroll
        for (int r = 0; r < 16; ++r) t[r] = (r == i16) ? 1.f : 0.f;
#pragma unroll
        for (int r = 1; r < 16; ++r) {
            float sacc = 0.f;
#pragma unroll
            for (int j4 = 0; j4 < r; j4 += 4) {
                const float4 av = *(const float4*)(Nb + r * 64 + j4);
                sacc += av.x * t[j4];
                if (j4 + 1 < r) sacc += av.y * t[j4 + 1];
                if (j4 + 2 < r) sacc += av.z * t[j4 + 2];
                if (j4 + 3 < r) sacc += av.w * t[j4 + 3];
            }
            t[r] -= sacc;
        }
        WSYNC();
#pragma unroll
        for (int r = 0; r < 16; ++r) AT[(16 * q4 + r) * 64 + 16 * q4 + i16] = t[r];
        WSYNC();
    }
    __builtin_amdgcn_sched_barrier(0);
    {
#pragma unroll
        for (int pass = 0; pass < 2; ++pass) {
            f32x4 Y[4][4];
            const bf16_t* src = pass == 0 ? vbase : kbase;
#pragma unroll
            for (int bi = 0; bi < 4; ++bi)
#pragma unroll
                for (int r = 0; r < 4; ++r) {
                    const uint2 w = *(const uint2*)(src + (16 * bi + 4 * q4 + r) * 1536 + 4 * i16);
                    Y[bi][0][r] = __uint_as_float(w.x << 16); Y[bi][1][r] = __uint_as_float(w.x & 0xffff0000u); Y[bi][2][r] = __uint_as_float(w.y << 16); Y[bi][3][r] = __uint_as_float(w.y & 0xffff0000u);
                }
            if (pass == 1) {
#pragma unroll
                for (int nt = 0; nt < 4; ++nt) {
                    bf16_t* Kdg = a.gKd() + ((size_t)u * 64 + 4 * i16 + nt) * 64;
#pragma unroll
                    for (int bi = 0; bi < 4; ++bi) {
                        const float4 ed = *(const float4*)(ED + 16 * bi + 4 * q4);
                        uint2 w; w.x = cvtpk(Y[bi][nt][0] * ed.x, Y[bi][nt][1] * ed.y); w.y = cvtpk(Y[bi][nt][2] * ed.z, Y[bi][nt][3] * ed.w);
                        *(uint2*)(Kdg + 8 * ((4 * (bi >> 1) + q4) ^ ((4 * i16 + nt) & 7)) + 4 * (bi & 1)) = w;
                    }
                }
            }
#pragma unroll
            for (int bi = 0; bi < 4; ++bi) {
                const float4 btv = *(const float4*)(BT + 16 * bi + 4 * q4), egv = *(const float4*)(EG + 16 * bi + 4 * q4);
                const f32x4 sc = pass == 0 ? (f32x4){btv.x, btv.y, btv.z, btv.w} : (f32x4){btv.x * egv.x, btv.y * egv.y, btv.z * egv.z, btv.w * egv.w};
#pragma unroll
                for (int nt = 0; nt < 4; ++nt) Y[bi][nt] = Y[bi][nt] * sc;
            }
#pragma unroll
            for (int bi = 0; bi < 4; ++bi) {
                f32x4 mfr[4];
#pragma unroll
                for (int bj = 0; bj <= bi; ++bj) { const f32x4 v = *(const f32x4*)(AT + (16 * bi + i16) * 64 + 16 * bj + 4 * q4); mfr[bj] = (bi == bj) ? v : -v; }
#pragma unroll
                for (int bj = 0; bj < bi; ++bj)
#pragma unroll
                    for (int s4 = 0; s4 < 4; ++s4)
#pragma unroll
                        for (int nt = 0; nt < 4; ++nt) Y[bi][nt] = __builtin_amdgcn_mfma_f32_16x16x4f32(mfr[bj][s4], Y[bj][nt][s4], Y[bi][nt], 0, 0, 0);
                f32x4 X[4];
#pragma unroll
                for (int nt = 0; nt < 4; ++nt) X[nt] = (f32x4){0.f, 0.f, 0.f, 0.f};
#pragma unroll
                for (int s4 = 0; s4 < 4; ++s4)
#pragma unroll
                    for (int nt = 0; nt < 4; ++nt) X[nt] = __builtin_amdgcn_mfma_f32_16x16x4f32(mfr[bi][s4], Y[bi][nt][s4], X[nt], 0, 0, 0);
#pragma unroll
                for (int nt = 0; nt < 4; ++nt) Y[bi][nt] = X[nt];
            }
            if (pass == 0) {
#pragma unroll
                for (int nt = 0; nt < 4; ++nt) {
                    float* UTg = a.gUT() + ((size_t)u * 64 + 4 * i16 + nt) * 64;
#pragma unroll
                    for (int bi = 0; bi < 4; ++bi) *(float4*)(UTg + 4 * ((4 * bi + q4) ^ ((4 * i16 + nt) & 15))) = (float4){Y[bi][nt][0], Y[bi][nt][1], Y[bi][nt][2], Y[bi][nt][3]};
                }
            } else {
                bf16_t* Wng = a.gWn() + (size_t)u * 4096; const int pp = pi_pos(4 * i16);
#pragma unroll
                for (int bi = 0; bi < 4; ++bi)
#pragma unroll
                    for (int r = 0; r < 4; ++r) { const int i = 16 * bi + 4 * q4 + r;
                        uint2 w; w.x = cvtpk(-Y[bi][0][r], -Y[bi][1][r]); w.y = cvtpk(-Y[bi][2][r], -Y[bi][3][r]);
                        *(uint2*)(Wng + i * 64 + (((pp >> 3) ^ (i & 7)) << 3) + (pp & 7)) = w; }
            }
            __builtin_amdgcn_sched_barrier(0);
        }
    }
    if (lane == 0) a.ggam()[u] = expf(gl);
}
__device__ __forceinline__ bf16x8 pack_acc2(const f32x4& x, const f32x4& y) {
    u32x4 w; w.x = cvtpk(x[0], x[1]); w.y = cvtpk(x[2], x[3]); w.z = cvtpk(y[0], y[1]); w.w = cvtpk(y[2], y[3]);
    return __builtin_bit_cast(bf16x8, w);
}
#define G2_SLOT 49152
__device__ __forceinline__ void g2_issue(const MK& a, size_t u, int n, LAS unsigned char* lds, int lw, int lane) {
    LAS unsigned char* dst = lds + (n % 3) * G2_SLOT;
    const char* srcs[4] = {(const char*)(a.gWn() + u * 4096), (const char*)(a.gQg() + u * 4096), (const char*)(a.gQK() + u * 4096), (const char*)(a.gKd() + u * 4096)};
#pragma unroll
    for (int m = 0; m < 4; ++m)
#pragma unroll
        for (int i = 0; i < 2; ++i) { const int piece = 2 * lw + i;
            __builtin_amdgcn_global_load_lds((const unsigned*)(srcs[m] + piece * 1024 + lane * 16), (LAS unsigned*)(dst + m * 8192 + piece * 1024), 16, 0, 0); }
    const char* us = (const char*)(a.gUT() + u * 4096);
#pragma unroll
    for (int i = 0; i < 4; ++i) { const int piece = 4 * lw + i;
        __builtin_amdgcn_global_load_lds((const unsigned*)(us + piece * 1024 + lane * 16), (LAS unsigned*)(dst + 32768 + piece * 1024), 16, 0, 0); }
}
__device__ __forceinline__ void gdn_scan_block(const MK& a, int bh, LAS unsigned char* lds) {
    const int tid = otid(), lane = tid & 63, wid = __builtin_amdgcn_readfirstlane(tid >> 6), i16 = lane & 15, q4 = lane >> 4;
    const int b = bh >> 3, h = bh & 7, sl = wid & 3;
    const bool loader = wid >= 4;
    f32x4 S[4];
#pragma unroll
    for (int mt = 0; mt < 4; ++mt) S[mt] = (f32x4){0.f, 0.f, 0.f, 0.f};
    __syncthreads();
    if (loader) { g2_issue(a, (size_t)bh * 32, 0, lds, wid - 4, lane); g2_issue(a, (size_t)bh * 32 + 1, 1, lds, wid - 4, lane); }
    for (int n = 0; n < 32; ++n) {
        if (loader) { if (n < 31) asm volatile("s_waitcnt vmcnt(12)" ::: "memory"); else asm volatile("s_waitcnt vmcnt(0)" ::: "memory"); }
        asm volatile("s_waitcnt lgkmcnt(0)" ::: "memory"); __builtin_amdgcn_s_barrier(); asm volatile("" ::: "memory");
        if (loader) { if (n + 2 < 32) g2_issue(a, (size_t)bh * 32 + n + 2, n + 2, lds, wid - 4, lane); }
        else {
            const LAS unsigned char* sb = lds + (n % 3) * G2_SLOT;
            const float gam = a.ggam()[(size_t)bh * 32 + n];
            bf16x8 Sb[2]; Sb[0] = pack_acc2(S[0], S[1]); Sb[1] = pack_acc2(S[2], S[3]);
            f32x4 Vn[4];
#pragma unroll
            for (int mt = 0; mt < 4; ++mt) Vn[mt] = *(const LAS f32x4*)(sb + 32768 + (16 * sl + i16) * 256 + 16 * ((4 * mt + q4) ^ i16));
#pragma unroll
            for (int mt = 0; mt < 4; ++mt)
#pragma unroll
                for (int ks = 0; ks < 2; ++ks) Vn[mt] = __builtin_amdgcn_mfma_f32_16x16x32_bf16(*(const LAS bf16x8*)(sb + (16 * mt + i16) * 128 + 16 * ((4 * ks + q4) ^ (i16 & 7))), Sb[ks], Vn[mt], 0, 0, 0);
            bf16x8 Vb[2]; Vb[0] = pack_acc2(Vn[0], Vn[1]); Vb[1] = pack_acc2(Vn[2], Vn[3]);
            f32x4 O[4];
#pragma unroll
            for (int mt = 0; mt < 4; ++mt) {
                O[mt] = (f32x4){0.f, 0.f, 0.f, 0.f};
#pragma unroll
                for (int ks = 0; ks < 2; ++ks) {
                    const int fo = (16 * mt + i16) * 128 + 16 * ((4 * ks + q4) ^ (i16 & 7));
                    O[mt] = __builtin_amdgcn_mfma_f32_16x16x32_bf16(*(const LAS bf16x8*)(sb + 8192 + fo), Sb[ks], O[mt], 0, 0, 0);
                    O[mt] = __builtin_amdgcn_mfma_f32_16x16x32_bf16(*(const LAS bf16x8*)(sb + 16384 + fo), Vb[ks], O[mt], 0, 0, 0);
                }
            }
#pragma unroll
            for (int mt = 0; mt < 4; ++mt) {
                S[mt] = S[mt] * gam;
#pragma unroll
                for (int ks = 0; ks < 2; ++ks) S[mt] = __builtin_amdgcn_mfma_f32_16x16x32_bf16(*(const LAS bf16x8*)(sb + 24576 + (16 * mt + i16) * 128 + 16 * ((4 * ks + q4) ^ (i16 & 7))), Vb[ks], S[mt], 0, 0, 0);
            }
            float* og = a.goraw() + ((size_t)b * SEQ + n * 64 + 4 * q4) * 512 + h * 64 + 16 * sl + i16;
#pragma unroll
            for (int mt = 0; mt < 4; ++mt)
#pragma unroll
                for (int r = 0; r < 4; ++r) og[(size_t)(16 * mt + r) * 512] = O[mt][r];
        }
    }
    if (!loader) {
        float* so = a.out + O_GSP + ((size_t)bh * 64 + 4 * q4) * 64 + 16 * sl + i16;
#pragma unroll
        for (int mt = 0; mt < 4; ++mt)
#pragma unroll
            for (int r = 0; r < 4; ++r) so[(size_t)(16 * mt + r) * 64] = S[mt][r];
    }
    __syncthreads();
}
__device__ __forceinline__ void gdn_out_token(const MK& a, int row, int lane) {
    const float* op = a.goraw() + (size_t)row * 512 + 8 * lane;
    const float4 x0 = *(const float4*)op, x1 = *(const float4*)(op + 4);
    float o[8] = {x0.x, x0.y, x0.z, x0.w, x1.x, x1.y, x1.z, x1.w}, zg[8];
    bf8_to_f32(*(const bf16x8*)(a.Z() + (size_t)row * ZW + OFF_Z + 8 * lane), zg);
    float ss = 0.f;
#pragma unroll
    for (int e = 0; e < 8; ++e) ss += o[e] * o[e];
    ss = sum8(ss);
    const float rs = rsqrtf(ss * (1.f / 64.f) + EPSV);
    const float4 g0 = *(const float4*)(a.g_gdn_out + 8 * (lane & 7)), g1 = *(const float4*)(a.g_gdn_out + 8 * (lane & 7) + 4);
    const float gg_[8] = {g0.x, g0.y, g0.z, g0.w, g1.x, g1.y, g1.z, g1.w};
#pragma unroll
    for (int e = 0; e < 8; ++e) o[e] = o[e] * rs * gg_[e] * zg[e] * fast_sigmoid(zg[e]);
    *(bf16x8*)(a.omix() + (size_t)row * 1024 + 8 * lane) = f32_to_bf8(o);
}

#define SSLOT 32768
#define TL_OFF (3 * SSLOT)
#define CST 264
#define KR_OFF (TL_OFF + 2 * 32 * CST * 2)
#define WQ_OFF (KR_OFF + 4 * 4096)
#define QR_OFF (WQ_OFF + 2048)
#define PG_OFF (QR_OFF + 1024)
#define PT_OFF (PG_OFF + 64)
#define AL_OFF (PT_OFF + 1024)
#define SAMP_LDS_END (AL_OFF + 64)
__device__ __forceinline__ void samp_issue(const MK& a, int g, LAS unsigned char* lds, int wid, int lane) {
    const int phys = __builtin_amdgcn_readfirstlane(((const LAS int*)(lds + PG_OFF))[g >> 2]);
    const int tok0 = (g & 3) * 32 + 4 * wid;
    const float* cs = a.cache_ckv + ((size_t)phys * 128 + tok0) * 256 + lane * 4;
#pragma unroll
    for (int i = 0; i < 4; ++i) __builtin_amdgcn_global_load_lds((const unsigned*)(cs + i * 256), (LAS unsigned*)(lds + (g % 3) * SSLOT + (4 * wid + i) * 1024), 16, 0, 0);
    if (wid < 4) { const int tl = lane >> 3, cg = (lane & 7) ^ (((tl >> 1) & 1) | ((wid & 1) << 2));
        __builtin_amdgcn_global_load_lds((const unsigned*)(a.cache_krope + ((size_t)phys * 128 + (g & 3) * 32 + 8 * wid + tl) * 32 + cg * 4), (LAS unsigned*)(lds + KR_OFF + (g & 3) * 4096 + wid * 1024), 16, 0, 0); }
}
typedef unsigned u32x2 __attribute__((ext_vector_type(2)));
__device__ __forceinline__ void samp_convert(int g, LAS unsigned char* lds, int tid) {
    const int st = tid >> 4, l16 = tid & 15;
    const LAS float* src = (const LAS float*)(lds + (g % 3) * SSLOT) + st * 256 + 4 * l16;
    LAS bf16_t* dst = (LAS bf16_t*)(lds + TL_OFF + (g & 1) * 32 * CST * 2) + st * CST + 4 * l16;
    f32x4 x[4];
#pragma unroll
    for (int k = 0; k < 4; ++k) x[k] = *(const LAS f32x4*)(src + 64 * k);
#pragma unroll
    for (int k = 0; k < 4; ++k) { u32x2 w; w.x = cvtpk(x[k][0], x[k][1]); w.y = cvtpk(x[k][2], x[k][3]); *(LAS u32x2*)(dst + 64 * k) = w; }
}
#define SAMP_WAITV(n5, n4) do { if (h < 4) asm volatile("s_waitcnt vmcnt(" #n5 ")" ::: "memory"); else asm volatile("s_waitcnt vmcnt(" #n4 ")" ::: "memory"); } while (0)
#define SAMP_BAR() do { asm volatile("s_waitcnt lgkmcnt(0)" ::: "memory"); __builtin_amdgcn_s_barrier(); asm volatile("" ::: "memory"); } while (0)
__device__ __forceinline__ void samp_attn_unit(const MK& a, int u, char* smem, LAS unsigned char* lds) {
    const int tid = otid(), lane = tid & 63, h = __builtin_amdgcn_readfirstlane(tid >> 6), i16 = lane & 15, q4 = lane >> 4;
    const int b = u >> 3, sp = u & 7;
    float* WQ = (float*)(smem + WQ_OFF);
    float* QR = (float*)(smem + QR_OFF);
    int* PG = (int*)(smem + PG_OFF);
    const float SCL = 0.14724445f;
    post_q_item(a, (NPT + b) * 8 + h, lane);
    __syncthreads();
    {
        const int h_ = tid >> 6, l_ = tid & 63, q4_ = l_ >> 4, idx = l_ & 15, d = 16 * (idx >> 2) + 4 * q4_ + (idx & 3);
        WQ[tid] = a.g_k_nope[d] * a.qh()[((size_t)(NPT + b) * 8 + h_) * 96 + d] * SCL;
        if (tid < 256) QR[tid] = a.qh()[((size_t)(NPT + b) * 8 + (tid >> 5)) * 96 + 64 + (tid & 31)] * SCL;
        if (tid < 16) PG[tid] = a.page_table[b * NPAGES + sp * 16 + tid];
    }
    bf16x8 wf[4][8];
#pragma unroll
    for (int mt = 0; mt < 4; ++mt)
#pragma unroll
        for (int ks = 0; ks < 8; ++ks) wf[mt][ks] = *(const bf16x8*)(a.WknT() + (size_t)(h * 64 + 16 * mt + i16) * 256 + 32 * ks + 8 * q4);
#pragma unroll
    for (int mt = 0; mt < 4; ++mt)
#pragma unroll
        for (int ks = 0; ks < 8; ++ks) asm volatile("" : "+v"(wf[mt][ks]));
    __syncthreads();
    samp_issue(a, 0, lds, h, lane); samp_issue(a, 1, lds, h, lane); samp_issue(a, 2, lds, h, lane);
    SAMP_WAITV(10, 8);
    SAMP_BAR();
    samp_convert(0, lds, tid);
    const LAS float* QRl = (const LAS float*)(lds + QR_OFF) + h * 32 + 8 * q4;
    const LAS float* WQl = (const LAS float*)(lds + WQ_OFF) + (h * 4 + q4) * 16;
    f32x4 wqr[4], qrr[2];
#pragma unroll
    for (int mt = 0; mt < 4; ++mt) wqr[mt] = *(const LAS f32x4*)(WQl + 4 * mt);
    qrr[0] = *(const LAS f32x4*)QRl; qrr[1] = *(const LAS f32x4*)(QRl + 4);
    float m = -INFINITY, lsum = 0.f;
    f32x4 latv[2]; latv[0] = (f32x4){0.f, 0.f, 0.f, 0.f}; latv[1] = (f32x4){0.f, 0.f, 0.f, 0.f};
    for (int g = 0; g < 64; ++g) {
        SAMP_BAR();
        if (g + 3 < 64) samp_issue(a, g + 3, lds, h, lane);
        const LAS bf16_t* Tl = (const LAS bf16_t*)(lds + TL_OFF + (g & 1) * 32 * CST * 2); const LAS float* KR = (const LAS float*)(lds + KR_OFF + (g & 3) * 4096);
        float scv;
        {
            float ssp[2], dotp[2], rdp[2];
            f32x4 acc[2][4];
#pragma unroll
            for (int hf = 0; hf < 2; ++hf)
#pragma unroll
                for (int mt = 0; mt < 4; ++mt) acc[hf][mt] = (f32x4){0.f, 0.f, 0.f, 0.f};
            const LAS bf16_t* cp0 = Tl + i16 * CST + 8 * q4; const LAS bf16_t* cp1 = cp0 + 16 * CST;
            bf16x8 c0 = *(const LAS bf16x8*)cp0, c1 = *(const LAS bf16x8*)cp1;
#pragma unroll
            for (int ks = 0; ks < 8; ++ks) {
                bf16x8 n0 = c0, n1 = c1;
                if (ks < 7) { n0 = *(const LAS bf16x8*)(cp0 + 32 * (ks + 1)); n1 = *(const LAS bf16x8*)(cp1 + 32 * (ks + 1)); }
#pragma unroll
                for (int mt = 0; mt < 4; ++mt) { acc[0][mt] = __builtin_amdgcn_mfma_f32_16x16x32_bf16(wf[mt][ks], c0, acc[0][mt], 0, 0, 0); acc[1][mt] = __builtin_amdgcn_mfma_f32_16x16x32_bf16(wf[mt][ks], c1, acc[1][mt], 0, 0, 0); }
                c0 = n0; c1 = n1;
            }
#pragma unroll
            for (int hf = 0; hf < 2; ++hf) {
                f32x2_t ss2 = {0.f, 0.f}, dot2 = {0.f, 0.f}, rd2 = {0.f, 0.f};
#pragma unroll
                for (int mt = 0; mt < 4; ++mt) {
                    const f32x4 wq = wqr[mt];
                    const f32x4 av = acc[hf][mt];
                    const f32x2_t lo = __builtin_shufflevector(av, av, 0, 1), hi = __builtin_shufflevector(av, av, 2, 3);
                    ss2 = __builtin_elementwise_fma(lo, lo, ss2); ss2 = __builtin_elementwise_fma(hi, hi, ss2);
                    dot2 = __builtin_elementwise_fma(lo, __builtin_shufflevector(wq, wq, 0, 1), dot2); dot2 = __builtin_elementwise_fma(hi, __builtin_shufflevector(wq, wq, 2, 3), dot2);
                }
                {
                    const int kc = (2 * q4) ^ ((i16 >> 1) & 5);
                    const LAS float* kp = KR + (16 * hf + i16) * 32;
                    const f32x4 k0 = *(const LAS f32x4*)(kp + 4 * kc), k1 = *(const LAS f32x4*)(kp + 4 * (kc ^ 1)), q0 = qrr[0], q1 = qrr[1];
                    rd2 = __builtin_elementwise_fma(__builtin_shufflevector(k0, k0, 0, 1), __builtin_shufflevector(q0, q0, 0, 1), rd2); rd2 = __builtin_elementwise_fma(__builtin_shufflevector(k0, k0, 2, 3), __builtin_shufflevector(q0, q0, 2, 3), rd2);
                    rd2 = __builtin_elementwise_fma(__builtin_shufflevector(k1, k1, 0, 1), __builtin_shufflevector(q1, q1, 0, 1), rd2); rd2 = __builtin_elementwise_fma(__builtin_shufflevector(k1, k1, 2, 3), __builtin_shufflevector(q1, q1, 2, 3), rd2);
                }
                ssp[hf] = ss2[0] + ss2[1]; dotp[hf] = dot2[0] + dot2[1]; rdp[hf] = rd2[0] + rd2[1];
            }
            const auto s1 = __builtin_amdgcn_permlane16_swap(__float_as_uint(ssp[0]), __float_as_uint(ssp[1]), false, false);
            const auto s2 = __builtin_amdgcn_permlane16_swap(__float_as_uint(dotp[0]), __float_as_uint(dotp[1]), false, false);
            const auto s3 = __builtin_amdgcn_permlane16_swap(__float_as_uint(rdp[0]), __float_as_uint(rdp[1]), false, false);
            const float u1 = __uint_as_float(s1[0]) + __uint_as_float(s1[1]), u2 = __uint_as_float(s2[0]) + __uint_as_float(s2[1]), u3 = __uint_as_float(s3[0]) + __uint_as_float(s3[1]);
            const auto t1 = __builtin_amdgcn_permlane32_swap(__float_as_uint(u1), __float_as_uint(u2), false, false);
            const float t = __uint_as_float(t1[0]) + __uint_as_float(t1[1]);
            const auto t2 = __builtin_amdgcn_permlane32_swap(__float_as_uint(t), __float_as_uint(t), false, false);
            const float ssv = __uint_as_float(t2[0]), dotv = __uint_as_float(t2[1]);
            const float rdv = add_x32(u3);
            scv = dotv * rsqrtf(ssv * (1.f / 64.f) + EPSV) + rdv;
        }
        float gm = max16(scv);
        { const auto r = __builtin_amdgcn_permlane16_swap(__float_as_uint(gm), __float_as_uint(gm), false, false); gm = fmaxf(__uint_as_float(r[0]), __uint_as_float(r[1])); }
        const float mn = fmaxf(m, gm);
        const float alpha = __builtin_amdgcn_exp2f(m - mn), pv = __builtin_amdgcn_exp2f(scv - mn);
        m = mn;
        lsum = lsum * alpha + pv;
        if (q4 < 2) { ((LAS float*)(lds + PT_OFF))[h * 32 + lane] = pv; if (lane == 0) ((LAS float*)(lds + AL_OFF))[h] = alpha; }
        if (g <= 60) SAMP_WAITV(10, 8); else if (g == 61) SAMP_WAITV(5, 4); else SAMP_WAITV(0, 0);
        SAMP_BAR();
        {
            u32x4 pw = {0u, 0u, 0u, 0u};
            if (i16 < 8) { const f32x4 pa = *(const LAS f32x4*)(lds + PT_OFF + (i16 * 32 + 8 * q4) * 4), pb_ = *(const LAS f32x4*)(lds + PT_OFF + (i16 * 32 + 8 * q4 + 4) * 4);
                pw.x = cvtpk(pa[0], pa[1]); pw.y = cvtpk(pa[2], pa[3]); pw.z = cvtpk(pb_[0], pb_[1]); pw.w = cvtpk(pb_[2], pb_[3]); }
            const bf16x8 pfr = __builtin_bit_cast(bf16x8, pw);
            const f32x4 al = *(const LAS f32x4*)(lds + AL_OFF + (q4 & 1) * 16);
            const unsigned tb0 = (unsigned)(size_t)((const LAS bf16_t*)(lds + TL_OFF + (g & 1) * 32 * CST * 2) + (8 * q4 + (i16 >> 2)) * CST + 32 * h + 4 * (i16 & 3));
            s16x4 c0[2], c1[2];
            static_assert(4 * CST * 2 == 2112, "tr offsets");
            asm volatile("ds_read_b64_tr_b16 %0, %4\n\tds_read_b64_tr_b16 %1, %4 offset:2112\n\tds_read_b64_tr_b16 %2, %4 offset:32\n\tds_read_b64_tr_b16 %3, %4 offset:2144\n\ts_waitcnt lgkmcnt(0)"
                         : "=&v"(c0[0]), "=&v"(c1[0]), "=&v"(c0[1]), "=&v"(c1[1]) : "v"(tb0) : "memory");
#pragma unroll
            for (int nt = 0; nt < 2; ++nt) {
                const bf16x8 cfr = __builtin_shufflevector(c0[nt], c1[nt], 0, 1, 2, 3, 4, 5, 6, 7);
                latv[nt] = latv[nt] * al;
                latv[nt] = __builtin_amdgcn_mfma_f32_16x16x32_bf16(pfr, cfr, latv[nt], 0, 0, 0);
            }
        }
        if (g + 1 < 64) samp_convert(g + 1, lds, tid);
    }
    lsum = add_x16(sum16(lsum));
    if (lane == 0) { float* o = a.part() + ((size_t)u * 8 + h) * 260; o[0] = m * 0.69314718f; o[1] = lsum; }
    if (q4 < 2) {
#pragma unroll
        for (int nt = 0; nt < 2; ++nt)
#pragma unroll
            for (int r = 0; r < 4; ++r) a.part()[((size_t)u * 8 + 4 * q4 + r) * 260 + 4 + 32 * h + 16 * nt + i16] = latv[nt][r];
    }
}
__device__ __forceinline__ void samp_comb_unit(const MK& a, int u, char* smem) {
    float* slat = (float*)smem; float* red = slat + 256;
    const int b = u >> 3, h = u & 7, tid = otid(), lane = tid & 63, wid = tid >> 6;
    const size_t row = NPT + b;
    const float* q = a.qh() + (row * 8 + h) * 96;
    float sp = q[lane] * a.kh()[(row * 8 + h) * 64 + lane];
    if (lane < 32) sp += q[64 + lane] * a.krf()[row * 32 + lane];
    const float s_self = wave_sum(sp) * 0.10206207261596577f;
    float pm[8], m = s_self;
#pragma unroll
    for (int s = 0; s < 8; ++s) { pm[s] = a.part()[((size_t)(b * 8 + s) * 8 + h) * 260]; m = fmaxf(m, pm[s]); }
    const float pself = __expf(s_self - m);
    float l = pself, lat = 0.f;
    __syncthreads();
#pragma unroll
    for (int s = 0; s < 8; ++s) {
        const float* p = a.part() + ((size_t)(b * 8 + s) * 8 + h) * 260;
        const float w = __expf(pm[s] - m);
        l += p[1] * w; if (tid < 256) lat += p[4 + tid] * w;
    }
    if (tid < 256) slat[tid] = lat;
    __syncthreads();
    {
        const float* wv = a.w_kv_b + (size_t)(32 * wid) * 1024 + h * 128 + 64 + lane;
        float o = 0.f;
#pragma unroll 8
        for (int c = 0; c < 32; ++c) o += slat[32 * wid + c] * wv[(size_t)c * 1024];
        red[wid * 64 + lane] = o;
    }
    __syncthreads();
    if (tid < 64) {
        float o = pself * a.KV()[row * 1024 + h * 128 + 64 + tid];
#pragma unroll
        for (int w = 0; w < 8; ++w) o += red[w * 64 + tid];
        a.omix()[row * 1024 + 512 + h * 64 + tid] = f2bf(o / l);
    }
}

#define XB_TMO      128
#define XB_XCNT(j)  (256  + 64 * (j))
#define XB_XSUB(j)  (1280 + 64 * (j))
#define XB_XGEN(j)  (2304 + 64 * (j))
#define XB_TOP      3328
#define XB_TOPGEN   3392
#define XCD_BAR_WORDS 3456
#define XB_SPIN_CAP (1u << 18)

__device__ __forceinline__ unsigned xb_ld(unsigned* p)              { return __hip_atomic_load(p, __ATOMIC_RELAXED, __HIP_MEMORY_SCOPE_AGENT); }
__device__ __forceinline__ unsigned xb_add(unsigned* p, unsigned v) { return __hip_atomic_fetch_add(p, v, __ATOMIC_RELAXED, __HIP_MEMORY_SCOPE_AGENT); }
__device__ __forceinline__ unsigned xb_xcc_id() { return (unsigned)__builtin_amdgcn_s_getreg((3 << 11) | 20) & 0xFu; }
#define XB_SPIN(cond, bar) do { unsigned _sp = 0; while (cond) { __builtin_amdgcn_s_sleep(1); \
    if ((++_sp & 255u) == 0u) { if (xb_ld(&(bar)[XB_TMO])) break; if (_sp > XB_SPIN_CAP) { atomicAdd(&(bar)[XB_TMO], 1u); break; } } } } while (0)

struct XcdBarrier {
    unsigned* bar; unsigned x;
    volatile LAS unsigned* st;
};

__device__ __forceinline__ XcdBarrier xcd_barrier_post(unsigned* bar, volatile LAS unsigned* st) {
    XcdBarrier b; b.bar = bar; b.x = xb_xcc_id(); b.st = st;
    if (threadIdx.x == 0) (void)xb_add(&bar[XB_XCNT(b.x)], 1u);
    return b;
}
__device__ __forceinline__ void xcd_barrier_complete(unsigned* bar, unsigned x, unsigned& nloc, unsigned& nx) {
    const unsigned G = gridDim.x * gridDim.y * gridDim.z;
    unsigned sum, cnt, mine, sp = 0u;
    for (;;) {
        sum = 0u; cnt = 0u; mine = 0u;
#pragma unroll
        for (unsigned j = 0; j < 16; ++j) { const unsigned c = xb_ld(&bar[XB_XCNT(j)]); sum += c; cnt += (c > 0u) ? 1u : 0u; mine = (j == x) ? c : mine; }
        if (sum == G) break;
        __builtin_amdgcn_s_sleep(1);
        if ((++sp & 255u) == 0u) { if (xb_ld(&bar[XB_TMO])) break; if (sp > XB_SPIN_CAP) { atomicAdd(&bar[XB_TMO], 1u); break; } }
    }
    nloc = mine > 0u ? mine : 1u; nx = cnt > 0u ? cnt : 1u;
}

__device__ __forceinline__ void xcd_barrier(const XcdBarrier& b) {
    asm volatile("s_waitcnt vmcnt(0)" ::: "memory");
    __syncthreads();
    if (threadIdx.x == 0) {
        unsigned* bar = b.bar;
        __builtin_amdgcn_s_waitcnt(0);
        unsigned nloc = b.st[0], nx = b.st[1];
        if (nloc == 0u) { xcd_barrier_complete(bar, b.x, nloc, nx); b.st[0] = nloc; b.st[1] = nx; }
        const unsigned old = xb_add(&bar[XB_XSUB(b.x)], 1u);
        const unsigned gen = old / nloc;
        if (old + 1u == (gen + 1u) * nloc) {
            __builtin_amdgcn_fence(__ATOMIC_RELEASE, "agent");
            asm volatile("s_waitcnt vmcnt(0)" ::: "memory");
            const unsigned og = xb_add(&bar[XB_TOP], 1u);
            const unsigned tg = og / nx;
            if (og + 1u == (tg + 1u) * nx) xb_add(&bar[XB_TOPGEN], 1u);
            else XB_SPIN(xb_ld(&bar[XB_TOPGEN]) == tg, bar);
            __builtin_amdgcn_fence(__ATOMIC_ACQUIRE, "agent");
            xb_add(&bar[XB_XGEN(b.x)], 1u);
            asm volatile("s_waitcnt vmcnt(0)" ::: "memory");
        } else {
            XB_SPIN(xb_ld(&bar[XB_XGEN(b.x)]) == gen, bar);
            __builtin_amdgcn_fence(__ATOMIC_ACQUIRE, "agent");
            asm volatile("s_waitcnt vmcnt(0)" ::: "memory");
        }
    }
    __syncthreads();
}

__device__ __forceinline__ void late_weight_items(const MK& a, int gwl, int ngwl, float* scr, int lane) {
    const int T4 = 32 * 16, T5 = 176 * 16, T7 = 32 * 44, T8 = 32 * 16, TT = T4 + T5 + T7 + T8;
    for (int it = gwl; it < TT; it += ngwl) {
        int r = it;
        if (r < T4) { const int nt_ = r % 32, kb = r / 32; wt_item(a.w_o, 1024, 32 * nt_, 32, a.WoT(), 1024, 32 * nt_, 64 * kb, scr, lane); continue; } r -= T4;
        if (r < T5) { const int nt_ = r % 176, kb = r / 176, pn = nt_ >> 3, wi = nt_ & 7;
            wt_item(wi < 4 ? a.w_gate : a.w_up, DFF, pn * 128 + (wi & 3) * 32, 32, a.WguT(), 1024, 32 * nt_, 64 * kb, scr, lane); continue; } r -= T5;
        if (r < T7) { const int nt_ = r % 32, kb = r / 32; wt_item(a.w_down, 1024, 32 * nt_, 32, a.WdT(), DFF, 32 * nt_, 64 * kb, scr, lane); continue; } r -= T7;
        { const int nt_ = r % 32, kb = r / 32; wt_item(a.w_ple_gate, 1024, 32 * nt_, 32, a.WpgT(), 1024, 32 * nt_, 64 * kb, scr, lane); }
    }
}

#define XB_ST_OFF 155648
#define LDS_BYTES 155904
static_assert(SAMP_LDS_END <= LDS_BYTES, "LDS map");
#define GSYNC() do { xcd_barrier(xbar); } while (0)
__global__ __launch_bounds__(NTHR, 2) void mega(MK a) {
    cg::grid_group grid = cg::this_grid();
    char* smem = (char*)lds_raw;
    LAS unsigned char* lds = (LAS unsigned char*)lds_raw;
    otid_init();
    if (threadIdx.x < 2) ((LAS unsigned*)(lds_raw + XB_ST_OFF))[threadIdx.x] = 0u;
    __syncthreads();
    const XcdBarrier xbar = xcd_barrier_post(a.ctl(), (volatile LAS unsigned*)(LAS void*)(lds_raw + XB_ST_OFF));
    const int bid = blockIdx.x, nb = gridDim.x, ngw = nb * NWAVE;
#define LOCAL_IDS const int tid = otid(), lane = tid & 63, wid = __builtin_amdgcn_readfirstlane(tid >> 6), half = tid >> 8, gw = bid * NWAVE + wid; (void)lane; (void)half; (void)gw; (void)wid;

    {
    LOCAL_IDS
    {
        const int T0 = 88 * 16, T1 = 24 * 6, T2 = 32 * 4, T3 = 16 * 4, T9 = 32 * 4;
        const int TT = T0 + T1 + T2 + T3 + T9;
        float* scr = (float*)(smem + wid * 8704);
        for (int it = gw; it < TT; it += ngw) {
            int r = it;
            if (r < T0) { const int nt_ = r % 88, kb = r / 88, nv = 2736 - 32 * nt_; wt_item(a.w_in, 2736, 32 * nt_, nv < 0 ? 0 : (nv > 32 ? 32 : nv), a.WinT(), 1024, 32 * nt_, 64 * kb, scr, lane); continue; } r -= T0;
            if (r < T1) { const int nt_ = r % 24, kb = r / 24; wt_item(a.w_q_b, 768, 32 * nt_, 32, a.WqbT(), 384, 32 * nt_, 64 * kb, scr, lane); continue; } r -= T1;
            if (r < T2) { const int nt_ = r % 32, kb = r / 32; wt_item(a.w_kv_b, 1024, 32 * nt_, 32, a.WkvT(), 256, 32 * nt_, 64 * kb, scr, lane); continue; } r -= T2;
            if (r < T3) { const int nt_ = r % 16, kb = r / 16, h = nt_ >> 1; wt_item(a.w_kv_b, 1024, h * 128 + 32 * (nt_ & 1), 32, a.WknT(), 256, 32 * nt_, 64 * kb, scr, lane); continue; } r -= T3;
            { const int nt_ = r % 32, kb = r / 32; wt_item(a.w_ple_proj, 1024, 32 * nt_, 32, a.WppT(), 256, 32 * nt_, 64 * kb, scr, lane); }
        }
        for (int e = (bid * NTHR + tid); e < 2049 * 16; e += nb * NTHR) {
            const int pos = e >> 4, i = e & 15; const float ang = (pos == 2048 ? (float)PAST : (float)pos) * powf(10000.f, -(float)i / 16.f);
            a.ropecs()[pos * 32 + i] = cosf(ang); a.ropecs()[pos * 32 + 16 + i] = sinf(ang);
        }
        for (int row = gw; row < MPAD; row += ngw) {
            const float* src = row < NPT ? a.x_prompt + (size_t)row * 1024 : a.x_sample + (size_t)(row < NTOK ? row - NPT : 0) * 1024;
            rms1024_row(src, a.g_attn, a.xn() + (size_t)row * 1024, row >= NTOK, lane);
            ushort4 w = {0, 0, 0, 0};
            if (row < NTOK) { const float* ps = row < NPT ? a.p_prompt + (size_t)row * 256 : a.p_sample + (size_t)(row - NPT) * 256; const float4 v = *(const float4*)(ps + lane * 4); w.x = f2bf(v.x); w.y = f2bf(v.y); w.z = f2bf(v.z); w.w = f2bf(v.w); }
            *(ushort4*)(a.pb() + (size_t)row * 256 + lane * 4) = w;
            if (row >= NTOK) { for (int j = 0; j < 4; ++j) { ushort4 z = {0, 0, 0, 0}; *(ushort4*)(a.omix() + (size_t)row * 1024 + lane * 4 + 256 * j) = z; } }
        }
    }
    }
    if (a.out == nullptr) grid.sync();
    GSYNC();
    {
    LOCAL_IDS
    pg_gemm(lds, a.xn(), a.WinT(), NPT, ZW, 1024, PgBf16{a.Z(), ZW});
    gemm_sample_rows_ks<false>(a.xn(), 1024, a.WinT(), 1024, ZW, EwBf16{a.Z(), ZW}, smem, bid, nb);
    }
    GSYNC();
    {
    LOCAL_IDS
    for (int e = tid; e < 4 * 1536 / 4; e += NTHR) ((float4*)smem)[e] = ((const float4*)a.w_conv)[e];
    __syncthreads();
    for (int run = gw; run < NPT / 8 + NST; run += ngw) post_in_run(a, run, lane, (const float*)smem);
    }
    GSYNC();
    {
    LOCAL_IDS
    for (int u = gw; u < 2048; u += ngw) gdn_prep_unit(a, u, lane, smem + wid * GDN_WLDS);
    }
    {
    LOCAL_IDS
    for (int v = gw; v < NST * 64; v += ngw) gdn_unit(a, v >> 6, (v >> 3) & 7, v & 7, a.state_gdn, a.out + O_GSS, NPT, 1, lane, smem + wid * GDN_WLDS);
    __syncthreads();
    }
    GSYNC();
    {
    LOCAL_IDS
    pg_gemm(lds, a.qan(), a.WqbT(), NPT, 768, 384, PgBf16{a.qraw(), 768});
    pg_gemm(lds, a.ckvb(), a.WkvT(), NPT, 1024, 256, PgBf16{a.kvraw(), 1024}, nb > 64 ? nb - 64 : 0);
    gemm_sample_rows<false>(a.qan(), 384, a.WqbT(), 384, 768, EwF32{a.Q(), 768}, smem, bid, nb, 64);
    gemm_sample_rows<false>(a.ckvb(), 256, a.WkvT(), 256, 1024, EwF32{a.KV(), 1024}, smem, bid, nb, 72);
    for (int bh_ = nb - 1 - bid; bh_ < 64; bh_ += nb) gdn_scan_block(a, bh_, lds);
    if (nb > 64 && bid < nb - 64) {
        pg_gemm(lds, a.pb(), a.WppT(), NPT, 1024, 256, PgBf16{a.PP(), 1024}, nb - 64);
        __syncthreads();
        late_weight_items(a, bid * NWAVE + wid, (nb - 64) * NWAVE, (float*)(smem + wid * 8704), lane);
    } else if (nb <= 64) { pg_gemm(lds, a.pb(), a.WppT(), NPT, 1024, 256, PgBf16{a.PP(), 1024}); __syncthreads(); late_weight_items(a, gw, ngw, (float*)(smem + wid * 8704), lane); }
    gemm_sample_rows<false>(a.pb(), 256, a.WppT(), 256, 1024, EwBf16{a.PP(), 1024}, smem, bid, nb, 80);
    }
    GSYNC();
    {
    LOCAL_IDS
    for (int idx = gw; idx < NST * 8; idx += ngw) { post_q_item(a, NPT * 8 + idx, lane); post_kv_item(a, NPT * 8 + idx, lane); }
    for (int row = gw; row < NTOK; row += ngw) gdn_out_token(a, row, lane);
    for (int pr = bid; pr < 256; pr += nb) { const int bh_ = pr >> 2, s_ = pr & 3; attn_block(a, bh_ >> 3, bh_ & 7, 7 - s_, smem); attn_block(a, bh_ >> 3, bh_ & 7, s_, smem); }
    for (int u = bid; u < NST * 8; u += nb) samp_attn_unit(a, u, smem, lds);
    }
    GSYNC();
    {
    LOCAL_IDS
    for (int u = bid; u < NST * 8; u += nb) samp_comb_unit(a, u, smem);
    }
    GSYNC();
    {
    LOCAL_IDS
    pg_gemm(lds, a.omix(), a.WoT(), NPT, 1024, 1024, PgResXB{a.x_prompt, a.H()});
    gemm_sample_rows_ks<false, EwResX, 1>(a.omix(), 1024, a.WoT(), 1024, 1024, EwResX{a.x_sample, a.H()}, smem, bid, nb);
    }
    GSYNC();
    {
    LOCAL_IDS
    for (int row = gw; row < MPAD; row += ngw) rms1024_row_b(a.H() + (size_t)row * 1024, a.g_ffn, a.un() + (size_t)row * 1024, row >= NTOK, lane);
    }
    GSYNC();
    {
    LOCAL_IDS
    pg_gemm(lds, a.un(), a.WguT(), NPT, 2 * DFF, 1024, PgSwiglu{a.hid()});
    gemm_sample_rows_ks<true>(a.un(), 1024, a.WguT(), 1024, 2 * DFF, EwBf16{a.hid(), DFF}, smem, bid, nb);
    }
    GSYNC();
    {
    LOCAL_IDS
    pg_gemm(lds, a.hid(), a.WdT(), NPT, 1024, DFF, PgResBB{a.H(), a.H2()});
    gemm_sample_rows_ks<false, EwResH, 1>(a.hid(), DFF, a.WdT(), DFF, 1024, EwResH{a.H(), a.H2()}, smem, bid, nb);
    }
    GSYNC();
    {
    LOCAL_IDS
    for (int row = gw; row < MPAD; row += ngw) rms1024_row_b(a.H2() + (size_t)row * 1024, a.g_ple, a.un2() + (size_t)row * 1024, row >= NTOK, lane);
    }
    GSYNC();
    {
    LOCAL_IDS
    pg_gemm(lds, a.un2(), a.WpgT(), NPT, 1024, 1024, PgPleB{a.H2(), a.PP(), a.out});
    gemm_sample_rows_ks<false, EwPle, 1>(a.un2(), 1024, a.WpgT(), 1024, 1024, EwPle{a.H2(), a.PP(), a.out}, smem, bid, nb);
    }
}

static inline char* carve(char*& p, size_t bytes) { char* r = p; p += (bytes + 255) & ~(size_t)255; return r; }

extern "C" void kernel_launch(void* const* d_in, const int* in_sizes, int n_in, void* d_out, int out_size, void* d_ws, size_t ws_size, hipStream_t stream) {
    MK a{};
    a.x_prompt = (const float*)d_in[0]; a.x_sample = (const float*)d_in[1]; a.cache_ckv = (const float*)d_in[2]; a.cache_krope = (const float*)d_in[3];
    a.state_gdn = (const float*)d_in[4]; a.state_conv = (const float*)d_in[5]; a.page_table = (const int*)d_in[6]; a.p_prompt = (const float*)d_in[7]; a.p_sample = (const float*)d_in[8];
    a.g_attn = (const float*)d_in[9]; a.w_in = (const float*)d_in[10]; a.w_conv = (const float*)d_in[11]; a.a_log = (const float*)d_in[12]; a.dt_bias = (const float*)d_in[13];
    a.g_gdn_out = (const float*)d_in[14]; a.g_q_a = (const float*)d_in[15]; a.w_q_b = (const float*)d_in[16]; a.g_q_nope = (const float*)d_in[17]; a.g_q_rope = (const float*)d_in[18];
    a.g_kv_a = (const float*)d_in[19]; a.g_k_rope = (const float*)d_in[20]; a.w_kv_b = (const float*)d_in[21]; a.g_k_nope = (const float*)d_in[22]; a.w_o = (const float*)d_in[23];
    a.g_ffn = (const float*)d_in[24]; a.w_gate = (const float*)d_in[25]; a.w_up = (const float*)d_in[26]; a.w_down = (const float*)d_in[27]; a.g_ple = (const float*)d_in[28];
    a.w_ple_gate = (const float*)d_in[29]; a.w_ple_proj = (const float*)d_in[30];
    a.out = (float*)d_out;
    a.ws = (char*)d_ws;
    if (WS_TOTAL > ws_size) { fprintf(stderr, "kernel_launch: workspace too small: need %zu have %zu\n", (size_t)WS_TOTAL, ws_size); return; }

    static int grid_blocks = 0;
    if (!grid_blocks) {
        int dev = 0, cus = 0, per_cu = 0;
        (void)hipGetDevice(&dev);
        (void)hipDeviceGetAttribute(&cus, hipDeviceAttributeMultiprocessorCount, dev);
        (void)hipFuncSetAttribute((const void*)mega, hipFuncAttributeMaxDynamicSharedMemorySize, LDS_BYTES);
        (void)hipOccupancyMaxActiveBlocksPerMultiprocessor(&per_cu, (const void*)mega, NTHR, LDS_BYTES);
        if (per_cu < 1) fprintf(stderr, "kernel_launch: occupancy query says %d blocks/CU\n", per_cu);
        grid_blocks = cus;
    }
    (void)hipMemsetAsync((char*)d_ws + WOF_ctl, 0, 16384, stream);
    void* args[] = {&a};
    hipError_t e = hipLaunchCooperativeKernel((const void*)mega, dim3(grid_blocks), dim3(NTHR), args, LDS_BYTES, stream);
    if (e != hipSuccess) fprintf(stderr, "cooperative launch failed: %s (grid %d)\n", hipGetErrorString(e), grid_blocks);
}
```

Measured before the change: 1.018 ms.

## Deepen attention prefetch, bf16 UT scratch, merge conv and prep phases, reorder work

```diff
diff --git a/kernel.hip b/kernel.hip
--- a/kernel.hip
+++ b/kernel.hip
@@ -439,9 +439,9 @@
     }
 };
 template <class Epi>
-__device__ __forceinline__ void pg_gemm(LAS unsigned char* lds, const bf16_t* A, const bf16_t* Bt, int M, int N, int K, const Epi& E, int glow = 0) {
+__device__ __forceinline__ void pg_gemm(LAS unsigned char* lds, const bf16_t* A, const bf16_t* Bt, int M, int N, int K, const Epi& E, int glow = 0, int grot = 0) {
     pg8::Gemm g{A, Bt, M, N, K}; pg8::StaticOrder S;
-    if (glow > 0) { if ((int)blockIdx.x >= glow) return; S.init(M, N, glow, (int)blockIdx.x); }
+    if (glow > 0) { if ((int)blockIdx.x >= glow) return; S.init(M, N, glow, ((int)blockIdx.x + grot) % glow); }
     else S.init(M, N, (int)gridDim.x, (int)blockIdx.x);
     pg8::gemm_phase<Epi, pg8::StaticOrder, true, true>(lds, g, S, E);
 }
@@ -729,64 +729,63 @@
     const int tid = otid(), lane = tid & 63, wid = tid >> 6, r32 = lane & 31, hi = lane >> 5;
     const int qrow = qb * 256 + wid * 32 + r32;
     const int wq0 = qb * 256 + wid * 32;
-    bf16x8 qf[6];
-    {
-        const float SCL = 0.14724445f;
-        const bf16_t* Qg = a.qraw() + ((size_t)b * SEQ + qrow) * 768 + h * 96 + 8 * hi;
-        float qv[6][8];
-#pragma unroll
-        for (int ds = 0; ds < 6; ++ds) bf8_to_f32(*(const bf16x8*)(Qg + 16 * ds), qv[ds]);
-        float sn_ = 0.f, sr_ = 0.f;
-#pragma unroll
-        for (int j = 0; j < 8; ++j) { sn_ += qv[0][j] * qv[0][j] + qv[1][j] * qv[1][j] + qv[2][j] * qv[2][j] + qv[3][j] * qv[3][j]; sr_ += qv[4][j] * qv[4][j] + qv[5][j] * qv[5][j]; }
-        sn_ = add_x32(sn_); sr_ = add_x32(sr_);
-        const float rsn = rsqrtf(sn_ * (1.f / 64.f) + EPSV) * SCL, rsr = rsqrtf(sr_ * (1.f / 32.f) + EPSV);
-#pragma unroll
-        for (int ds = 0; ds < 4; ++ds) {
-            float o[8];
-#pragma unroll
-            for (int j = 0; j < 8; ++j) o[j] = qv[ds][j] * rsn * a.g_q_nope[16 * ds + 8 * hi + j];
-            qf[ds] = f32_to_bf8(o);
-        }
-        const float* tb = a.ropecs() + (size_t)qrow * 32 + 8 * hi;
-        float o4[8], o5[8];
-#pragma unroll
-        for (int j = 0; j < 8; ++j) {
-            const float x1 = qv[4][j] * rsr * a.g_q_rope[8 * hi + j], x2 = qv[5][j] * rsr * a.g_q_rope[16 + 8 * hi + j], cs = tb[j], sn = tb[16 + j];
-            o4[j] = (x1 * cs - x2 * sn) * SCL; o5[j] = (x1 * sn + x2 * cs) * SCL;
-        }
-        qf[4] = f32_to_bf8(o4); qf[5] = f32_to_bf8(o5);
-    }
-    f32x16 o0, o1;
-#pragma unroll
-    for (int r = 0; r < 16; ++r) { o0[r] = 0.f; o1[r] = 0.f; }
-    float m = 0.f, l = 0.f;
-    f32x16 negm;
-#pragma unroll
-    for (int r = 0; r < 16; ++r) negm[r] = 0.f;
-    const int nt = qb * 4 + 4;
     const int vr = tid >> 3, vc = tid & 7, rr_ = (tid >> 2) & 63, rc = tid & 3;
     const bf16_t* KVg = a.kvraw() + (size_t)b * SEQ * 1024 + h * 128 + (size_t)vr * 1024 + vc * 8;
     const bf16_t* KRg = a.krb() + (size_t)b * SEQ * 32 + (size_t)rr_ * 32 + rc * 8;
     float gk[8];
 #pragma unroll
     for (int j = 0; j < 8; ++j) gk[j] = a.g_k_nope[8 * vc + j];
-    bf16x8 kr0, kr1, vr0;
-#define ATT_LOAD(tt) do { kr0 = *(const bf16x8*)(KVg + (size_t)(tt) * 64 * 1024); vr0 = *(const bf16x8*)(KVg + (size_t)(tt) * 64 * 1024 + 64); if (tid < 256) kr1 = *(const bf16x8*)(KRg + (size_t)(tt) * 64 * 32); } while (0)
-#define ATT_STORE(buf) do { bf16_t* Ks_ = (bf16_t*)(smem + (buf) * ATT_BUF); bf16_t* Vs_ = Ks_ + 64 * KST; \
-        float x_[8]; bf8_to_f32(kr0, x_); float ss_ = 0.f; _Pragma("unroll") for (int j = 0; j < 8; ++j) ss_ += x_[j] * x_[j]; \
+    bf16x8 krA, k1A, vrA, krB, k1B, vrB;
+#define ATT_LOAD(tt, K0, V0, K1) do { K0 = *(const bf16x8*)(KVg + (size_t)(tt) * 64 * 1024); V0 = *(const bf16x8*)(KVg + (size_t)(tt) * 64 * 1024 + 64); if (tid < 256) K1 = *(const bf16x8*)(KRg + (size_t)(tt) * 64 * 32); } while (0)
+#define ATT_STORE(buf, K0, V0, K1) do { bf16_t* Ks_ = (bf16_t*)(smem + (buf) * ATT_BUF); bf16_t* Vs_ = Ks_ + 64 * KST; \
+        float x_[8]; bf8_to_f32(K0, x_); float ss_ = 0.f; _Pragma("unroll") for (int j = 0; j < 8; ++j) ss_ += x_[j] * x_[j]; \
         ss_ = sum8(ss_); const float rs_ = rsqrtf(ss_ * (1.f / 64.f) + EPSV); \
         _Pragma("unroll") for (int j = 0; j < 8; ++j) x_[j] *= rs_ * gk[j]; \
-        *(bf16x8*)(Ks_ + vr * KST + vc * 8) = f32_to_bf8(x_); *(bf16x8*)(Vs_ + vr * VST + vc * 8) = vr0; \
-        if (tid < 256) *(bf16x8*)(Ks_ + rr_ * KST + 64 + rc * 8) = kr1; } while (0)
-    ATT_LOAD(0);
+        *(bf16x8*)(Ks_ + vr * KST + vc * 8) = f32_to_bf8(x_); *(bf16x8*)(Vs_ + vr * VST + vc * 8) = V0; \
+        if (tid < 256) *(bf16x8*)(Ks_ + rr_ * KST + 64 + rc * 8) = K1; } while (0)
+    ATT_LOAD(0, krA, vrA, k1A); ATT_LOAD(1, krB, vrB, k1B);
+    bf16x8 qf[6];
+    {
+        const float SCL = 0.14724445f;
+        const bf16_t* Qg = a.qraw() + ((size_t)b * SEQ + qrow) * 768 + h * 96 + 8 * hi;
+        float qv[6][8];
+#pragma unroll
+        for (int ds = 0; ds < 6; ++ds) bf8_to_f32(*(const bf16x8*)(Qg + 16 * ds), qv[ds]);
+        float sn_ = 0.f, sr_ = 0.f;
+#pragma unroll
+        for (int j = 0; j < 8; ++j) { sn_ += qv[0][j] * qv[0][j] + qv[1][j] * qv[1][j] + qv[2][j] * qv[2][j] + qv[3][j] * qv[3][j]; sr_ += qv[4][j] * qv[4][j] + qv[5][j] * qv[5][j]; }
+        sn_ = add_x32(sn_); sr_ = add_x32(sr_);
+        const float rsn = rsqrtf(sn_ * (1.f / 64.f) + EPSV) * SCL, rsr = rsqrtf(sr_ * (1.f / 32.f) + EPSV);
+#pragma unroll
+        for (int ds = 0; ds < 4; ++ds) {
+            float o[8];
+#pragma unroll
+            for (int j = 0; j < 8; ++j) o[j] = qv[ds][j] * rsn * a.g_q_nope[16 * ds + 8 * hi + j];
+            qf[ds] = f32_to_bf8(o);
+        }
+        const float* tb = a.ropecs() + (size_t)qrow * 32 + 8 * hi;
+        float o4[8], o5[8];
+#pragma unroll
+        for (int j = 0; j < 8; ++j) {
+            const float x1 = qv[4][j] * rsr * a.g_q_rope[8 * hi + j], x2 = qv[5][j] * rsr * a.g_q_rope[16 + 8 * hi + j], cs = tb[j], sn = tb[16 + j];
+            o4[j] = (x1 * cs - x2 * sn) * SCL; o5[j] = (x1 * sn + x2 * cs) * SCL;
+        }
+        qf[4] = f32_to_bf8(o4); qf[5] = f32_to_bf8(o5);
+    }
+    f32x16 o0, o1;
+#pragma unroll
+    for (int r = 0; r < 16; ++r) { o0[r] = 0.f; o1[r] = 0.f; }
+    float m = 0.f, l = 0.f;
+    f32x16 negm;
+#pragma unroll
+    for (int r = 0; r < 16; ++r) negm[r] = 0.f;
+    const int nt = qb * 4 + 4;
     __syncthreads();
-    ATT_STORE(0);
+    ATT_STORE(0, krA, vrA, k1A); ATT_STORE(1, krB, vrB, k1B);
     __syncthreads();
     const int i16 = lane & 15, qq = i16 >> 2, pp = i16 & 3, g1 = (lane >> 4) & 1;
-    for (int t = 0; t < nt; ++t) {
-        const bf16_t* Ks = (const bf16_t*)(smem + (t & 1) * ATT_BUF); const bf16_t* Vs = Ks + 64 * KST;
-        if (t + 1 < nt) ATT_LOAD(t + 1);
+    auto tile_compute = [&](const int t) {
+        const bf16_t* Ks = (const bf16_t*)(smem + (t & 3) * ATT_BUF); const bf16_t* Vs = Ks + 64 * KST;
         if (64 * t <= wq0 + 31) {
             f32x16 p0, p1;
 #pragma unroll
@@ -804,7 +803,7 @@
 #pragma unroll
             for (int r = 1; r < 16; ++r) mx = fmaxf(mx, fmaxf(p0[r], p1[r]));
             mx = max_x32(mx);
-            const float delta = t == 0 ? mx : fmaxf(mx, 0.f);
+            const float delta = t == 0 ? mx : (mx > 8.f ? mx : 0.f);
             if (__any(delta != 0.f)) {
                 m += delta;
                 const float f = t == 0 ? 1.f : __builtin_amdgcn_exp2f(-delta);
@@ -829,7 +828,11 @@
                 o1 = __builtin_amdgcn_mfma_f32_32x32x16_bf16(vc_, pf[ks], o1, 0, 0, 0);
             }
         }
-        if (t + 1 < nt) ATT_STORE((t + 1) & 1);
+    };
+    for (int t = 0; t < nt; t += 2) {
+        if (t + 2 < nt) { ATT_LOAD(t + 2, krA, vrA, k1A); ATT_LOAD(t + 3, krB, vrB, k1B); }
+        tile_compute(t); tile_compute(t + 1);
+        if (t + 2 < nt) { ATT_STORE((t + 2) & 3, krA, vrA, k1A); ATT_STORE((t + 3) & 3, krB, vrB, k1B); }
         __syncthreads();
     }
     l = add_x32(l);
@@ -911,6 +914,14 @@
     const size_t row0 = (size_t)b * SEQ + n * 64;
     float* AT = (float*)wsm; float* GC = (float*)(wsm + 16384); float* BT = GC + 64;
     const bf16_t* qbase = a.qkv() + row0 * 1536 + h * 64; const bf16_t* kbase = qbase + 512; const bf16_t* vbase = qbase + 1024;
+    bf16x8 kf[4][2], qf[4][2];
+#pragma unroll
+    for (int mt = 0; mt < 4; ++mt)
+#pragma unroll
+        for (int ks = 0; ks < 2; ++ks) {
+            const int off = (16 * mt + i16) * 1536 + 32 * ks + 8 * q4;
+            kf[mt][ks] = *(const bf16x8*)(kbase + off); qf[mt][ks] = *(const bf16x8*)(qbase + off);
+        }
     float g = a.gg()[(row0 + lane) * 8 + h];
     const float be_l = a.bb()[(row0 + lane) * 8 + h];
 #pragma unroll
@@ -922,14 +933,6 @@
     float* EG = BT + 64; float* ED = EG + 64;
     EG[lane] = expf(g); ED[lane] = expf(gl - g);
     WSYNC();
-    bf16x8 kf[4][2], qf[4][2];
-#pragma unroll
-    for (int mt = 0; mt < 4; ++mt)
-#pragma unroll
-        for (int ks = 0; ks < 2; ++ks) {
-            const int off = (16 * mt + i16) * 1536 + 32 * ks + 8 * q4;
-            kf[mt][ks] = *(const bf16x8*)(kbase + off); qf[mt][ks] = *(const bf16x8*)(qbase + off);
-        }
     char* QKg = (char*)(a.gQK() + (size_t)u * 4096);
     unsigned qoff[2][4];
 #pragma unroll
@@ -1057,9 +1060,10 @@
             if (pass == 0) {
 #pragma unroll
                 for (int nt = 0; nt < 4; ++nt) {
-                    float* UTg = a.gUT() + ((size_t)u * 64 + 4 * i16 + nt) * 64;
-#pragma unroll
-                    for (int bi = 0; bi < 4; ++bi) *(float4*)(UTg + 4 * ((4 * bi + q4) ^ ((4 * i16 + nt) & 15))) = (float4){Y[bi][nt][0], Y[bi][nt][1], Y[bi][nt][2], Y[bi][nt][3]};
+                    bf16_t* UTg = (bf16_t*)a.gUT() + ((size_t)u * 64 + 4 * i16 + nt) * 64;
+#pragma unroll
+                    for (int bi = 0; bi < 4; ++bi) { uint2 w; w.x = cvtpk(Y[bi][nt][0], Y[bi][nt][1]); w.y = cvtpk(Y[bi][nt][2], Y[bi][nt][3]);
+                        *(uint2*)(UTg + 4 * ((4 * bi + q4) ^ ((4 * i16 + nt) & 15))) = w; }
                 }
             } else {
                 bf16_t* Wng = a.gWn() + (size_t)u * 4096; const int pp = pi_pos(4 * i16);
@@ -1079,6 +1083,7 @@
     u32x4 w; w.x = cvtpk(x[0], x[1]); w.y = cvtpk(x[2], x[3]); w.z = cvtpk(y[0], y[1]); w.w = cvtpk(y[2], y[3]);
     return __builtin_bit_cast(bf16x8, w);
 }
+typedef unsigned u32x2 __attribute__((ext_vector_type(2)));
 #define G2_SLOT 49152
 __device__ __forceinline__ void g2_issue(const MK& a, size_t u, int n, LAS unsigned char* lds, int lw, int lane) {
     LAS unsigned char* dst = lds + (n % 3) * G2_SLOT;
@@ -1088,9 +1093,9 @@
 #pragma unroll
         for (int i = 0; i < 2; ++i) { const int piece = 2 * lw + i;
             __builtin_amdgcn_global_load_lds((const unsigned*)(srcs[m] + piece * 1024 + lane * 16), (LAS unsigned*)(dst + m * 8192 + piece * 1024), 16, 0, 0); }
-    const char* us = (const char*)(a.gUT() + u * 4096);
-#pragma unroll
-    for (int i = 0; i < 4; ++i) { const int piece = 4 * lw + i;
+    const char* us = (const char*)((const bf16_t*)a.gUT() + u * 4096);
+#pragma unroll
+    for (int i = 0; i < 2; ++i) { const int piece = 2 * lw + i;
         __builtin_amdgcn_global_load_lds((const unsigned*)(us + piece * 1024 + lane * 16), (LAS unsigned*)(dst + 32768 + piece * 1024), 16, 0, 0); }
 }
 __device__ __forceinline__ void gdn_scan_block(const MK& a, int bh, LAS unsigned char* lds) {
@@ -1101,22 +1106,33 @@
 #pragma unroll
     for (int mt = 0; mt < 4; ++mt) S[mt] = (f32x4){0.f, 0.f, 0.f, 0.f};
     __syncthreads();
+    const float gamv = a.ggam()[(size_t)bh * 32 + (lane & 31)];
     if (loader) { g2_issue(a, (size_t)bh * 32, 0, lds, wid - 4, lane); g2_issue(a, (size_t)bh * 32 + 1, 1, lds, wid - 4, lane); }
     for (int n = 0; n < 32; ++n) {
-        if (loader) { if (n < 31) asm volatile("s_waitcnt vmcnt(12)" ::: "memory"); else asm volatile("s_waitcnt vmcnt(0)" ::: "memory"); }
+        if (loader) { if (n < 31) asm volatile("s_waitcnt vmcnt(10)" ::: "memory"); else asm volatile("s_waitcnt vmcnt(0)" ::: "memory"); }
         asm volatile("s_waitcnt lgkmcnt(0)" ::: "memory"); __builtin_amdgcn_s_barrier(); asm volatile("" ::: "memory");
         if (loader) { if (n + 2 < 32) g2_issue(a, (size_t)bh * 32 + n + 2, n + 2, lds, wid - 4, lane); }
         else {
             const LAS unsigned char* sb = lds + (n % 3) * G2_SLOT;
-            const float gam = a.ggam()[(size_t)bh * 32 + n];
+            const float gam = __builtin_bit_cast(float, __builtin_amdgcn_readlane(__builtin_bit_cast(int, gamv), n));
+            bf16x8 fW[4][2], fQg[4][2], fQK[4][2], fKd[4][2];
+            f32x4 Vn[4];
+#pragma unroll
+            for (int mt = 0; mt < 4; ++mt) {
+                { const u32x2 uw = *(const LAS u32x2*)(sb + 32768 + (16 * sl + i16) * 128 + 8 * ((4 * mt + q4) ^ i16));
+                  Vn[mt] = (f32x4){__uint_as_float(uw.x << 16), __uint_as_float(uw.x & 0xffff0000u), __uint_as_float(uw.y << 16), __uint_as_float(uw.y & 0xffff0000u)}; }
+#pragma unroll
+                for (int ks = 0; ks < 2; ++ks) {
+                    const int fo = (16 * mt + i16) * 128 + 16 * ((4 * ks + q4) ^ (i16 & 7));
+                    fW[mt][ks] = *(const LAS bf16x8*)(sb + fo); fQg[mt][ks] = *(const LAS bf16x8*)(sb + 8192 + fo); fQK[mt][ks] = *(const LAS bf16x8*)(sb + 16384 + fo); fKd[mt][ks] = *(const LAS bf16x8*)(sb + 24576 + fo);
+                }
+            }
+            __builtin_amdgcn_sched_barrier(0);
             bf16x8 Sb[2]; Sb[0] = pack_acc2(S[0], S[1]); Sb[1] = pack_acc2(S[2], S[3]);
-            f32x4 Vn[4];
-#pragma unroll
-            for (int mt = 0; mt < 4; ++mt) Vn[mt] = *(const LAS f32x4*)(sb + 32768 + (16 * sl + i16) * 256 + 16 * ((4 * mt + q4) ^ i16));
 #pragma unroll
             for (int mt = 0; mt < 4; ++mt)
 #pragma unroll
-                for (int ks = 0; ks < 2; ++ks) Vn[mt] = __builtin_amdgcn_mfma_f32_16x16x32_bf16(*(const LAS bf16x8*)(sb + (16 * mt + i16) * 128 + 16 * ((4 * ks + q4) ^ (i16 & 7))), Sb[ks], Vn[mt], 0, 0, 0);
+                for (int ks = 0; ks < 2; ++ks) Vn[mt] = __builtin_amdgcn_mfma_f32_16x16x32_bf16(fW[mt][ks], Sb[ks], Vn[mt], 0, 0, 0);
             bf16x8 Vb[2]; Vb[0] = pack_acc2(Vn[0], Vn[1]); Vb[1] = pack_acc2(Vn[2], Vn[3]);
             f32x4 O[4];
 #pragma unroll
@@ -1124,16 +1140,15 @@
                 O[mt] = (f32x4){0.f, 0.f, 0.f, 0.f};
 #pragma unroll
                 for (int ks = 0; ks < 2; ++ks) {
-                    const int fo = (16 * mt + i16) * 128 + 16 * ((4 * ks + q4) ^ (i16 & 7));
-                    O[mt] = __builtin_amdgcn_mfma_f32_16x16x32_bf16(*(const LAS bf16x8*)(sb + 8192 + fo), Sb[ks], O[mt], 0, 0, 0);
-                    O[mt] = __builtin_amdgcn_mfma_f32_16x16x32_bf16(*(const LAS bf16x8*)(sb + 16384 + fo), Vb[ks], O[mt], 0, 0, 0);
+                    O[mt] = __builtin_amdgcn_mfma_f32_16x16x32_bf16(fQg[mt][ks], Sb[ks], O[mt], 0, 0, 0);
+                    O[mt] = __builtin_amdgcn_mfma_f32_16x16x32_bf16(fQK[mt][ks], Vb[ks], O[mt], 0, 0, 0);
                 }
             }
 #pragma unroll
             for (int mt = 0; mt < 4; ++mt) {
                 S[mt] = S[mt] * gam;
 #pragma unroll
-                for (int ks = 0; ks < 2; ++ks) S[mt] = __builtin_amdgcn_mfma_f32_16x16x32_bf16(*(const LAS bf16x8*)(sb + 24576 + (16 * mt + i16) * 128 + 16 * ((4 * ks + q4) ^ (i16 & 7))), Vb[ks], S[mt], 0, 0, 0);
+                for (int ks = 0; ks < 2; ++ks) S[mt] = __builtin_amdgcn_mfma_f32_16x16x32_bf16(fKd[mt][ks], Vb[ks], S[mt], 0, 0, 0);
             }
             float* og = a.goraw() + ((size_t)b * SEQ + n * 64 + 4 * q4) * 512 + h * 64 + 16 * sl + i16;
 #pragma unroll
@@ -1178,16 +1193,17 @@
 #define PT_OFF (PG_OFF + 64)
 #define AL_OFF (PT_OFF + 1024)
 #define SAMP_LDS_END (AL_OFF + 64)
-__device__ __forceinline__ void samp_issue(const MK& a, int g, LAS unsigned char* lds, int wid, int lane) {
-    const int phys = __builtin_amdgcn_readfirstlane(((const LAS int*)(lds + PG_OFF))[g >> 2]);
+__device__ __forceinline__ void samp_issue_phys(const MK& a, int g, int phys, LAS unsigned char* lds, int wid, int lane) {
     const int tok0 = (g & 3) * 32 + 4 * wid;
     const float* cs = a.cache_ckv + ((size_t)phys * 128 + tok0) * 256 + lane * 4;
 #pragma unroll
-    for (int i = 0; i < 4; ++i) __builtin_amdgcn_global_load_lds((const unsigned*)(cs + i * 256), (LAS unsigned*)(lds + (g % 3) * SSLOT + (4 * wid + i) * 1024), 16, 0, 0);
+    for (int i = 0; i < 4; ++i) __builtin_amdgcn_global_load_lds((const unsigned*)(cs + i * 256), (LAS unsigned*)(lds + (g % 3) * SSLOT + (4 * wid + i) * 1024), 16, 0, 2);
     if (wid < 4) { const int tl = lane >> 3, cg = (lane & 7) ^ (((tl >> 1) & 1) | ((wid & 1) << 2));
-        __builtin_amdgcn_global_load_lds((const unsigned*)(a.cache_krope + ((size_t)phys * 128 + (g & 3) * 32 + 8 * wid + tl) * 32 + cg * 4), (LAS unsigned*)(lds + KR_OFF + (g & 3) * 4096 + wid * 1024), 16, 0, 0); }
-}
-typedef unsigned u32x2 __attribute__((ext_vector_type(2)));
+        __builtin_amdgcn_global_load_lds((const unsigned*)(a.cache_krope + ((size_t)phys * 128 + (g & 3) * 32 + 8 * wid + tl) * 32 + cg * 4), (LAS unsigned*)(lds + KR_OFF + (g & 3) * 4096 + wid * 1024), 16, 0, 2); }
+}
+__device__ __forceinline__ void samp_issue(const MK& a, int g, LAS unsigned char* lds, int wid, int lane) {
+    samp_issue_phys(a, g, __builtin_amdgcn_readfirstlane(((const LAS int*)(lds + PG_OFF))[g >> 2]), lds, wid, lane);
+}
 __device__ __forceinline__ void samp_convert(int g, LAS unsigned char* lds, int tid) {
     const int st = tid >> 4, l16 = tid & 15;
     const LAS float* src = (const LAS float*)(lds + (g % 3) * SSLOT) + st * 256 + 4 * l16;
@@ -1207,6 +1223,8 @@
     float* QR = (float*)(smem + QR_OFF);
     int* PG = (int*)(smem + PG_OFF);
     const float SCL = 0.14724445f;
+    { const int phys0 = __builtin_amdgcn_readfirstlane(a.page_table[b * NPAGES + sp * 16]);
+      samp_issue_phys(a, 0, phys0, lds, h, lane); samp_issue_phys(a, 1, phys0, lds, h, lane); samp_issue_phys(a, 2, phys0, lds, h, lane); }
     post_q_item(a, (NPT + b) * 8 + h, lane);
     __syncthreads();
     {
@@ -1224,8 +1242,6 @@
     for (int mt = 0; mt < 4; ++mt)
 #pragma unroll
         for (int ks = 0; ks < 8; ++ks) asm volatile("" : "+v"(wf[mt][ks]));
-    __syncthreads();
-    samp_issue(a, 0, lds, h, lane); samp_issue(a, 1, lds, h, lane); samp_issue(a, 2, lds, h, lane);
     SAMP_WAITV(10, 8);
     SAMP_BAR();
     samp_convert(0, lds, tid);
@@ -1501,12 +1517,20 @@
     LOCAL_IDS
     for (int e = tid; e < 4 * 1536 / 4; e += NTHR) ((float4*)smem)[e] = ((const float4*)a.w_conv)[e];
     __syncthreads();
-    for (int run = gw; run < NPT / 8 + NST; run += ngw) post_in_run(a, run, lane, (const float*)smem);
-    }
-    GSYNC();
+    const bool merged23 = (ngw == 2048);
+    if (merged23) {
+        post_in_run(a, gw, lane, (const float*)smem);
+        if (wid == 0) post_in_run(a, NPT / 8 + (bid >> 3), lane, (const float*)smem);
+    } else {
+        for (int run = gw; run < NPT / 8 + NST; run += ngw) post_in_run(a, run, lane, (const float*)smem);
+    }
+    }
+    if (gridDim.x * NWAVE != 2048) GSYNC();
+    else __syncthreads();
     {
     LOCAL_IDS
-    for (int u = gw; u < 2048; u += ngw) gdn_prep_unit(a, u, lane, smem + wid * GDN_WLDS);
+    if (ngw == 2048) gdn_prep_unit(a, (((bid >> 5) * 8 + wid) << 5) + (bid & 31), lane, smem + wid * GDN_WLDS);
+    else for (int u = gw; u < 2048; u += ngw) gdn_prep_unit(a, u, lane, smem + wid * GDN_WLDS);
     }
     {
     LOCAL_IDS
@@ -1518,22 +1542,22 @@
     LOCAL_IDS
     pg_gemm(lds, a.qan(), a.WqbT(), NPT, 768, 384, PgBf16{a.qraw(), 768});
     pg_gemm(lds, a.ckvb(), a.WkvT(), NPT, 1024, 256, PgBf16{a.kvraw(), 1024}, nb > 64 ? nb - 64 : 0);
-    gemm_sample_rows<false>(a.qan(), 384, a.WqbT(), 384, 768, EwF32{a.Q(), 768}, smem, bid, nb, 64);
-    gemm_sample_rows<false>(a.ckvb(), 256, a.WkvT(), 256, 1024, EwF32{a.KV(), 1024}, smem, bid, nb, 72);
+    gemm_sample_rows<false>(a.qan(), 384, a.WqbT(), 384, 768, EwF32{a.Q(), 768}, smem, bid, nb, 128);
+    gemm_sample_rows<false>(a.ckvb(), 256, a.WkvT(), 256, 1024, EwF32{a.KV(), 1024}, smem, bid, nb, 136);
     for (int bh_ = nb - 1 - bid; bh_ < 64; bh_ += nb) gdn_scan_block(a, bh_, lds);
     if (nb > 64 && bid < nb - 64) {
-        pg_gemm(lds, a.pb(), a.WppT(), NPT, 1024, 256, PgBf16{a.PP(), 1024}, nb - 64);
-        __syncthreads();
-        late_weight_items(a, bid * NWAVE + wid, (nb - 64) * NWAVE, (float*)(smem + wid * 8704), lane);
-    } else if (nb <= 64) { pg_gemm(lds, a.pb(), a.WppT(), NPT, 1024, 256, PgBf16{a.PP(), 1024}); __syncthreads(); late_weight_items(a, gw, ngw, (float*)(smem + wid * 8704), lane); }
-    gemm_sample_rows<false>(a.pb(), 256, a.WppT(), 256, 1024, EwBf16{a.PP(), 1024}, smem, bid, nb, 80);
+        pg_gemm(lds, a.pb(), a.WppT(), NPT, 1024, 256, PgBf16{a.PP(), 1024}, nb - 64, 2 * (nb - 64) / 3);
+    } else if (nb <= 64) { pg_gemm(lds, a.pb(), a.WppT(), NPT, 1024, 256, PgBf16{a.PP(), 1024}); }
+    __syncthreads();
+    late_weight_items(a, gw, ngw, (float*)(smem + wid * 8704), lane);
+    gemm_sample_rows<false>(a.pb(), 256, a.WppT(), 256, 1024, EwBf16{a.PP(), 1024}, smem, bid, nb, 144);
     }
     GSYNC();
     {
     LOCAL_IDS
     for (int idx = gw; idx < NST * 8; idx += ngw) { post_q_item(a, NPT * 8 + idx, lane); post_kv_item(a, NPT * 8 + idx, lane); }
     for (int row = gw; row < NTOK; row += ngw) gdn_out_token(a, row, lane);
-    for (int pr = bid; pr < 256; pr += nb) { const int bh_ = pr >> 2, s_ = pr & 3; attn_block(a, bh_ >> 3, bh_ & 7, 7 - s_, smem); attn_block(a, bh_ >> 3, bh_ & 7, s_, smem); }
+    for (int pr = bid; pr < 256; pr += nb) { const int bh_ = (pr & 7) * 8 + (pr >> 5), s_ = (pr >> 3) & 3; attn_block(a, bh_ >> 3, bh_ & 7, 7 - s_, smem); attn_block(a, bh_ >> 3, bh_ & 7, s_, smem); }
     for (int u = bid; u < NST * 8; u += nb) samp_attn_unit(a, u, smem, lds);
     }
     GSYNC();
```

New measurement: 989.3 us. 2.9% less time.
